# Kernel optimization log

Hardware: AMD Instinct MI355X
Metric: run time of the kernel (lower is better)

## Reference

```python
"""Hybrid bidirectional GLA + HGRN2 backbone layer for a latent diffusion / flow-matching generator.

Inputs:  x (BATCH, SEQ, D_MODEL) noisy latent tokens on a GRID_W-wide row-major grid,
         c (BATCH, D_MODEL) conditioning vector (timestep + pooled condition),
         ctx (BATCH, CTX_LEN, D_MODEL) context tokens (un-noised prefix of the same trunk),
         c_ctx (D_MODEL,) learned modulation vector for context tokens, plus per-layer weights.
Output:  latent stream (BATCH, SEQ, D_MODEL) after DEPTH layers.
Each layer: macaron half-step SwiGLU FFN -> parallel head groups {bidirectional GLA, bidirectional HGRN2}
behind one combined input projection and one output projection -> macaron half-step SwiGLU FFN.
Every sub-layer is adaLN-modulated (shift/scale/gate) and closed by a DeepNorm post-LayerNorm:
x <- LN(alpha * x + w * gate * sublayer(modulate(LN0(x)))).
Context tokens use the same weights, are modulated by c_ctx, and only read context; latent scans
start from the final context state of their own direction.
"""
import jax
import jax.numpy as jnp
from jax import lax
import numpy as np

D_MODEL = 1024
BATCH = 32
SEQ = 2048
DEPTH = 1

CTX_LEN = 256
GRID_W = 64
N_SUBLAYERS = 3
D_FF = 2816
FFN_HALF = 0.5
GLA_HEADS = 4
GLA_DK = 64
GLA_DV = 128
GLA_GATE_RANK = 16
GLA_GATE_NORMALIZER = 16.0
HGRN_HEADS = 4
HGRN_DK = 128
HGRN_DV = 128
GLA_QK = GLA_HEADS * GLA_DK
GLA_V = GLA_HEADS * GLA_DV
HGRN_K = HGRN_HEADS * HGRN_DK
HGRN_V = HGRN_HEADS * HGRN_DV
MIX_WIDTH = GLA_V + HGRN_V
IN_SPLITS = (GLA_QK, GLA_QK, GLA_V, GLA_V, GLA_GATE_RANK, GLA_GATE_RANK, HGRN_K, HGRN_K, HGRN_K, HGRN_V, HGRN_V)
IN_WIDTH = sum(IN_SPLITS)
CHUNK = 32
LN_EPS = 1e-5
NORM_EPS = 1e-6
POS_THETA = 10000.0
DN_ALPHA = (2.0 * DEPTH) ** 0.25
DN_BETA = (8.0 * DEPTH) ** -0.25


def layer_norm(x, gain=None, bias=None):
    xf = x.astype(jnp.float32)
    mu = jnp.mean(xf, axis=-1, keepdims=True)
    var = jnp.mean(jnp.square(xf - mu), axis=-1, keepdims=True)
    y = (xf - mu) * lax.rsqrt(var + LN_EPS)
    if gain is not None:
        y = y * gain.astype(jnp.float32) + bias.astype(jnp.float32)
    return y.astype(x.dtype)


def modulate(x, m, i):
    return layer_norm(x) * (1.0 + m[:, 3 * i][:, None, :]) + m[:, 3 * i + 1][:, None, :]


def residual_post_norm(x, y, gate, weight, gain, bias):
    return layer_norm(DN_ALPHA * x + weight * gate[:, None, :] * y, gain, bias)


def swiglu(h, w_in, w_out):
    gate, up = jnp.split(h @ w_in, 2, axis=-1)
    return (jax.nn.silu(gate) * up) @ w_out


def sincos_2d(rows, width, dim):
    r = jnp.repeat(jnp.arange(rows), width)
    col = jnp.tile(jnp.arange(width), rows)
    quarter = dim // 4
    omega = 1.0 / POS_THETA ** (jnp.arange(quarter, dtype=jnp.float32) / quarter)

    def emb(p):
        a = p.astype(jnp.float32)[:, None] * omega[None, :]
        return jnp.concatenate([jnp.sin(a), jnp.cos(a)], axis=-1)

    return jnp.concatenate([emb(r), emb(col)], axis=-1)


def to_heads(a, n_heads):
    b, t, _ = a.shape
    return a.reshape(b, t, n_heads, -1).transpose(0, 2, 1, 3)


def from_heads(a):
    b, h, t, d = a.shape
    return a.transpose(0, 2, 1, 3).reshape(b, t, h * d)


def chunk_gated_linear_attention(q, k, v, log_f, s0):
    """One-direction gated linear recurrence in chunkwise form.
    S_t = diag(exp(log_f_t)) S_{t-1} + k_t^T v_t,  o_t = q_t S_t.
    q, k, log_f: (B, H, T, K); v: (B, H, T, V); s0: (B, H, K, V). Returns o (B, H, T, V), S_T.
    """
    bsz, nh, t, _ = q.shape
    dv = v.shape[-1]
    n_chunks = t // CHUNK

    def split(a):
        return a.astype(jnp.float32).reshape(bsz, nh, n_chunks, CHUNK, a.shape[-1]).transpose(2, 0, 1, 3, 4)

    lower_tri = jnp.tril(jnp.ones((CHUNK, CHUNK), dtype=bool))

    def step(s, blk):
        qb, kb, vb, gb = blk
        b = jnp.cumsum(gb, axis=-2)
        b_last = b[..., -1:, :]
        q_dec = qb * jnp.exp(b)
        k_inv = kb * jnp.exp(-b)
        k_tail = kb * jnp.exp(b_last - b)
        att = jnp.where(lower_tri, jnp.einsum("bhik,bhjk->bhij", q_dec, k_inv), 0.0)
        o = jnp.einsum("bhij,bhjv->bhiv", att, vb) + jnp.einsum("bhik,bhkv->bhiv", q_dec, s)
        s_new = jnp.swapaxes(jnp.exp(b_last), -1, -2) * s + jnp.einsum("bhjk,bhjv->bhkv", k_tail, vb)
        return s_new, o

    s_final, o = lax.scan(step, s0.astype(jnp.float32), (split(q), split(k), split(v), split(log_f)))
    return o.transpose(1, 2, 0, 3, 4).reshape(bsz, nh, t, dv), s_final


def bidirectional_scan(lat, ctx):
    """lat / ctx: (q, k_fwd, k_bwd, v, log_f_fwd, log_f_bwd) in (B, H, T, d) layout.
    Context scans each direction from zero; latent scans start from that direction's final context state.
    Returns latent readout (sum of directions) and context readout (context-only).
    """
    q, k_f, k_b, v, g_f, g_b = lat
    qc, kc_f, kc_b, vc, gc_f, gc_b = ctx

    def flip(a):
        return jnp.flip(a, axis=2)

    zero = jnp.zeros(qc.shape[:2] + (qc.shape[-1], vc.shape[-1]), jnp.float32)
    oc_f, sc_f = chunk_gated_linear_attention(qc, kc_f, vc, gc_f, zero)
    oc_b, sc_b = chunk_gated_linear_attention(flip(qc), flip(kc_b), flip(vc), flip(gc_b), zero)
    o_f, _ = chunk_gated_linear_attention(q, k_f, v, g_f, sc_f)
    o_b, _ = chunk_gated_linear_attention(flip(q), flip(k_b), flip(v), flip(g_b), sc_b)
    return o_f + flip(o_b), oc_f + flip(oc_b)


def mixer_features(h, w_in, a2_f, a2_b, a_bias_f, a_bias_b, lb_f, lb_b):
    split_points = np.cumsum(IN_SPLITS)[:-1].tolist()
    (g_q, g_k, g_v, g_gate, g_lr_f, g_lr_b, r_q, r_f_f, r_f_b, r_i, r_gate) = jnp.split(h @ w_in, split_points, axis=-1)

    def gla_log_decay(lr, a2, bias):
        return to_heads(jax.nn.log_sigmoid((lr @ a2 + bias).astype(jnp.float32)) / GLA_GATE_NORMALIZER, GLA_HEADS)

    def hgrn_forget(z, lb):
        f = lb + (1.0 - lb) * jax.nn.sigmoid(z.astype(jnp.float32))
        return to_heads(jnp.log(f), HGRN_HEADS), to_heads(1.0 - f, HGRN_HEADS)

    k_gla = to_heads(g_k, GLA_HEADS)
    gla = (to_heads(g_q * GLA_DK ** -0.5, GLA_HEADS), k_gla, k_gla, to_heads(g_v, GLA_HEADS),
           gla_log_decay(g_lr_f, a2_f, a_bias_f), gla_log_decay(g_lr_b, a2_b, a_bias_b))
    logf_f, k_f = hgrn_forget(r_f_f, lb_f)
    logf_b, k_b = hgrn_forget(r_f_b, lb_b)
    hgrn = (to_heads(jax.nn.silu(r_q) * HGRN_DK ** -0.5, HGRN_HEADS), k_f, k_b, to_heads(r_i, HGRN_HEADS), logf_f, logf_b)
    return gla, hgrn, g_gate, r_gate


def gated_head_norm(o, gain, gate):
    o = o * lax.rsqrt(jnp.mean(jnp.square(o), axis=-1, keepdims=True) + NORM_EPS) * gain.astype(jnp.float32)
    return from_heads(o) * jax.nn.silu(gate.astype(jnp.float32))


def token_mixer(h, hc, with_ctx_output, w_in, a2_f, a2_b, a_bias_f, a_bias_b, lb_f, lb_b, gla_gain, hgrn_gain, w_out):
    gla, hgrn, gla_gate, hgrn_gate = mixer_features(h, w_in, a2_f, a2_b, a_bias_f, a_bias_b, lb_f, lb_b)
    gla_c, hgrn_c, gla_gate_c, hgrn_gate_c = mixer_features(hc, w_in, a2_f, a2_b, a_bias_f, a_bias_b, lb_f, lb_b)
    o_gla, oc_gla = bidirectional_scan(gla, gla_c)
    o_hgrn, oc_hgrn = bidirectional_scan(hgrn, hgrn_c)

    def project(o1, g1, o2, g2):
        merged = jnp.concatenate([gated_head_norm(o1, gla_gain, g1), gated_head_norm(o2, hgrn_gain, g2)], axis=-1)
        return merged.astype(w_out.dtype) @ w_out

    y = project(o_gla, gla_gate, o_hgrn, hgrn_gate)
    yc = project(oc_gla, gla_gate_c, oc_hgrn, hgrn_gate_c) if with_ctx_output else None
    return y, yc


def trunk_layer(x, xc, m, mc, update_ctx, ln_gain, ln_bias, ffn1_w_in, ffn1_w_out, w_mix_in,
                a2_f, a2_b, a_bias_f, a_bias_b, lb_f, lb_b, gla_gain, hgrn_gain, w_mix_out, ffn2_w_in, ffn2_w_out):
    x = residual_post_norm(x, swiglu(modulate(x, m, 0), ffn1_w_in, ffn1_w_out), m[:, 2], FFN_HALF, ln_gain[0], ln_bias[0])
    xc = residual_post_norm(xc, swiglu(modulate(xc, mc, 0), ffn1_w_in, ffn1_w_out), mc[:, 2], FFN_HALF, ln_gain[0], ln_bias[0])
    y, yc = token_mixer(modulate(x, m, 1), modulate(xc, mc, 1), update_ctx, w_mix_in, a2_f, a2_b, a_bias_f, a_bias_b,
                        lb_f, lb_b, gla_gain, hgrn_gain, w_mix_out)
    x = residual_post_norm(x, y, m[:, 5], 1.0, ln_gain[1], ln_bias[1])
    x = residual_post_norm(x, swiglu(modulate(x, m, 2), ffn2_w_in, ffn2_w_out), m[:, 8], FFN_HALF, ln_gain[2], ln_bias[2])
    if update_ctx:
        xc = residual_post_norm(xc, yc, mc[:, 5], 1.0, ln_gain[1], ln_bias[1])
        xc = residual_post_norm(xc, swiglu(modulate(xc, mc, 2), ffn2_w_in, ffn2_w_out), mc[:, 8], FFN_HALF, ln_gain[2], ln_bias[2])
    return x, xc


def setup_inputs(seed: int = 0) -> dict:
    key = jax.random.key(seed)
    ks = jax.random.split(key, 24)
    f32 = jnp.float32

    def w(k, shape, fan_in, scale=1.0):
        return jax.random.normal(k, shape, f32) * (scale * fan_in ** -0.5)

    def noise(k, shape, scale):
        return jax.random.normal(k, shape, f32) * scale

    n_mod = 3 * N_SUBLAYERS
    return {
        "x": jax.random.normal(ks[0], (BATCH, SEQ, D_MODEL), f32),
        "c": jax.random.normal(ks[1], (BATCH, D_MODEL), f32),
        "ctx": jax.random.normal(ks[2], (BATCH, CTX_LEN, D_MODEL), f32),
        "c_ctx": jax.random.normal(ks[3], (D_MODEL,), f32),
        "w_ada": w(ks[4], (DEPTH, D_MODEL, n_mod * D_MODEL), D_MODEL, 0.5),
        "b_ada": noise(ks[5], (DEPTH, n_mod * D_MODEL), 0.02),
        "ln_gain": 1.0 + noise(ks[6], (DEPTH, N_SUBLAYERS, D_MODEL), 0.05),
        "ln_bias": noise(ks[7], (DEPTH, N_SUBLAYERS, D_MODEL), 0.02),
        "ffn1_w_in": w(ks[8], (DEPTH, D_MODEL, 2 * D_FF), D_MODEL),
        "ffn1_w_out": w(ks[9], (DEPTH, D_FF, D_MODEL), D_FF, DN_BETA),
        "w_mix_in": w(ks[10], (DEPTH, D_MODEL, IN_WIDTH), D_MODEL),
        "gla_a2_fwd": w(ks[11], (DEPTH, GLA_GATE_RANK, GLA_QK), GLA_GATE_RANK),
        "gla_a2_bwd": w(ks[12], (DEPTH, GLA_GATE_RANK, GLA_QK), GLA_GATE_RANK),
        "gla_a_bias_fwd": noise(ks[13], (DEPTH, GLA_QK), 0.1),
        "gla_a_bias_bwd": noise(ks[14], (DEPTH, GLA_QK), 0.1),
        "hgrn_lb_logits": noise(ks[15], (2, DEPTH + 1, HGRN_K), 0.1),
        "gla_norm_gain": 1.0 + noise(ks[16], (DEPTH, GLA_DV), 0.05),
        "hgrn_norm_gain": 1.0 + noise(ks[17], (DEPTH, HGRN_DV), 0.05),
        "w_mix_out": w(ks[18], (DEPTH, MIX_WIDTH, D_MODEL), MIX_WIDTH, DN_BETA),
        "ffn2_w_in": w(ks[19], (DEPTH, D_MODEL, 2 * D_FF), D_MODEL),
        "ffn2_w_out": w(ks[20], (DEPTH, D_FF, D_MODEL), D_FF, DN_BETA),
    }


def reference(x, c, ctx, c_ctx, w_ada, b_ada, ln_gain, ln_bias, ffn1_w_in, ffn1_w_out, w_mix_in,
              gla_a2_fwd, gla_a2_bwd, gla_a_bias_fwd, gla_a_bias_bwd, hgrn_lb_logits,
              gla_norm_gain, hgrn_norm_gain, w_mix_out, ffn2_w_in, ffn2_w_out):
    bsz, n_tok, d = x.shape
    rows = n_tok // GRID_W
    x = x + sincos_2d(rows, GRID_W, d).astype(x.dtype)[None]
    xc = ctx
    lb = jnp.cumsum(jax.nn.softmax(hgrn_lb_logits.astype(jnp.float32), axis=1), axis=1)
    n_mod = 3 * N_SUBLAYERS
    for l in range(DEPTH):
        m = (jax.nn.silu(c) @ w_ada[l] + b_ada[l]).reshape(bsz, n_mod, d)
        mc = (jax.nn.silu(c_ctx) @ w_ada[l] + b_ada[l]).reshape(1, n_mod, d)
        x, xc = trunk_layer(x, xc, m, mc, l < DEPTH - 1, ln_gain[l], ln_bias[l], ffn1_w_in[l], ffn1_w_out[l], w_mix_in[l],
                            gla_a2_fwd[l], gla_a2_bwd[l], gla_a_bias_fwd[l], gla_a_bias_bwd[l], lb[0, l], lb[1, l],
                            gla_norm_gain[l], hgrn_norm_gain[l], w_mix_out[l], ffn2_w_in[l], ffn2_w_out[l])
    return x
```

## Files before the change

kernel.hip:

```cpp
#include <hip/hip_runtime.h>
#include <hip/hip_cooperative_groups.h>
#include <cstdio>
#include <cstdint>
namespace cg = cooperative_groups;
namespace pg8 {
#define PG8_LAS __attribute__((address_space(3)))
typedef unsigned short bf16_t;
typedef short bf16x8 __attribute__((ext_vector_type(8)));
typedef float f32x4 __attribute__((ext_vector_type(4)));
typedef unsigned u32x4 __attribute__((ext_vector_type(4)));
constexpr int BM = 256, BK = 64, HALF = 128, HTB = HALF * BK * 2  , STAGE_BYTES = 8 * HTB, NXCD = 8, WGM = 8;

__host__ __device__ __forceinline__ int lds_byte(int r, int c) { const int st = (r >> 4) * 2 + (c >> 5), rr = r & 15, cc = c & 31, ob = rr * 64 + cc * 2; return st * 1024 + (ob ^ (((ob >> 9) & 1) << 5)); }
__host__ __device__ __forceinline__ void stage_rc(int b, int& R, int& C) { const int st = b / 1024, sb = b % 1024, swz = sb ^ (((sb >> 9) & 1) << 5); R = (st >> 1) * 16 + swz / 64; C = (st & 1) * 32 + (swz % 64) / 2; }
__host__ __device__ __forceinline__ int perm32(int rho) { const int n = rho >> 4, i = rho & 15; return 8 * (i >> 2) + 4 * n + (i & 3); }

struct Unit { int pm, pn; };
struct Gemm { const bf16_t* A; const bf16_t* Bt; int M, N, K; };

struct StaticOrder {
    int nM, nN, nwg, G, c;
    __host__ __device__ void init(int M, int N, int G_, int c_) { nM = M / BM; nN = N / BM; nwg = nM * nN; G = G_; c = c_; }
    __host__ __device__ bool next(int i, Unit& u) const {
        const long L = (long)i * G + c; if (L >= nwg) return false;
        int wgid = (int)L; { const int q = nwg / NXCD, r = nwg % NXCD, xcd = wgid % NXCD, off = wgid / NXCD; wgid = (xcd < r ? xcd * (q + 1) : r * (q + 1) + (xcd - r) * q) + off; }
        const int nig = WGM * nN, gid = wgid / nig, fm = gid * WGM, gsz = (nM - fm) < WGM ? (nM - fm) : WGM;
        u.pm = fm + ((wgid % nig) % gsz); u.pn = (wgid % nig) / gsz; return true;
    }
    __device__ __forceinline__ void a_ready(const Unit&) const {}
    __device__ __forceinline__ void done(const Unit&) const {}
};

__device__ __forceinline__ unsigned cvt_pk_bf16(float lo, float hi) { unsigned r; asm volatile("v_cvt_pk_bf16_f32 %0, %1, %2" : "=v"(r) : "v"(lo), "v"(hi)); return r; }
typedef float f32x2 __attribute__((ext_vector_type(2)));
__device__ __forceinline__ float silu_f(float g) { return g * __builtin_amdgcn_rcpf(1.0f + __builtin_amdgcn_exp2f(-1.44269504089f * g)); }
struct EpiBf16Plain {
    static constexpr bool PERM = true, AFTER_DRAIN = false;
    bf16_t* O; int ldc;
    __device__ __forceinline__ void operator()(const f32x4 (&acc)[2][2][4][2], const Unit& u, int wr, int wc, int fr, int fq) const {
        const int row0 = u.pm * BM + wr * 64 + fr; const int col0 = u.pn * BM + wc * 32 + 8 * fq;
#pragma unroll
        for (int ai = 0; ai < 2; ++ai)
#pragma unroll
            for (int m = 0; m < 4; ++m) { bf16_t* rowp = O + (size_t)(row0 + ai * HALF + m * 16) * ldc + col0;
#pragma unroll
                for (int bj = 0; bj < 2; ++bj) { const f32x4 v0 = acc[ai][bj][m][0], v1 = acc[ai][bj][m][1];
                    u32x4 w; w.x = cvt_pk_bf16(v0[0], v0[1]); w.y = cvt_pk_bf16(v0[2], v0[3]); w.z = cvt_pk_bf16(v1[0], v1[1]); w.w = cvt_pk_bf16(v1[2], v1[3]);
                    *(u32x4*)(rowp + bj * HALF) = w; } }
    }
};
struct EpiBf16Blk {
    static constexpr bool PERM = true, AFTER_DRAIN = false;
    bf16_t* O; int Mrows;
    __device__ __forceinline__ void operator()(const f32x4 (&acc)[2][2][4][2], const Unit& u, int wr, int wc, int fr, int fq) const {
        const int row0 = u.pm * BM + wr * 64 + fr; const int col0 = wc * 32 + 8 * fq;
#pragma unroll
        for (int ai = 0; ai < 2; ++ai)
#pragma unroll
            for (int m = 0; m < 4; ++m) {
#pragma unroll
                for (int bj = 0; bj < 2; ++bj) { const f32x4 v0 = acc[ai][bj][m][0], v1 = acc[ai][bj][m][1];
                    u32x4 w; w.x = cvt_pk_bf16(v0[0], v0[1]); w.y = cvt_pk_bf16(v0[2], v0[3]); w.z = cvt_pk_bf16(v1[0], v1[1]); w.w = cvt_pk_bf16(v1[2], v1[3]);
                    *(u32x4*)(O + ((size_t)(2 * u.pn + bj) * Mrows + (row0 + ai * HALF + m * 16)) * 128 + col0) = w; } }
    }
};
struct EpiFeat {
    static constexpr bool PERM = true, AFTER_DRAIN = false;
    bf16_t* O; int Mrows; const float* oml;
    __device__ __forceinline__ void operator()(const f32x4 (&acc)[2][2][4][2], const Unit& u, int wr, int wc, int fr, int fq) const {
        const int row0 = u.pm * BM + wr * 64 + fr; const int col0 = wc * 32 + 8 * fq; const int pn = u.pn;
        const int mode = pn == 0 ? 1 : ((pn == 6 || pn == 7) ? 2 : ((pn >= 8 && pn <= 11) ? 3 : ((pn == 4 || pn == 5 || pn == 14 || pn == 15) ? 4 : 0)));
        const float* omp = oml + (pn >= 10 ? 512 : 0) + (pn & 1) * 256 + col0;
#pragma unroll
        for (int ai = 0; ai < 2; ++ai)
#pragma unroll
            for (int m = 0; m < 4; ++m) {
#pragma unroll
                for (int bj = 0; bj < 2; ++bj) { f32x4 v0 = acc[ai][bj][m][0], v1 = acc[ai][bj][m][1];
                    if (mode == 1) { v0 = v0 * 0.125f; v1 = v1 * 0.125f; }
                    else if (mode == 2) {
#pragma unroll
                        for (int e = 0; e < 4; ++e) { v0[e] = silu_f(v0[e]) * 0.08838834764831845f; v1[e] = silu_f(v1[e]) * 0.08838834764831845f; } }
                    else if (mode == 4) {
#pragma unroll
                        for (int e = 0; e < 4; ++e) { v0[e] = silu_f(v0[e]); v1[e] = silu_f(v1[e]); } }
                    else if (mode == 3) { const f32x4 o0 = *(const f32x4*)(omp + bj * HALF), o1 = *(const f32x4*)(omp + bj * HALF + 4);
#pragma unroll
                        for (int e = 0; e < 4; ++e) { v0[e] = o0[e] * __builtin_amdgcn_rcpf(1.0f + __builtin_amdgcn_exp2f(1.44269504089f * v0[e]));
                                                      v1[e] = o1[e] * __builtin_amdgcn_rcpf(1.0f + __builtin_amdgcn_exp2f(1.44269504089f * v1[e])); } }
                    u32x4 w; w.x = cvt_pk_bf16(v0[0], v0[1]); w.y = cvt_pk_bf16(v0[2], v0[3]); w.z = cvt_pk_bf16(v1[0], v1[1]); w.w = cvt_pk_bf16(v1[2], v1[3]);
                    *(u32x4*)(O + ((size_t)(2 * pn + bj) * Mrows + (row0 + ai * HALF + m * 16)) * 128 + col0) = w; } }
    }
};
struct EpiSwiGLU {
    static constexpr bool PERM = true, AFTER_DRAIN = false;
    bf16_t* O; int ldc;
    __device__ __forceinline__ void operator()(const f32x4 (&acc)[2][2][4][2], const Unit& u, int wr, int wc, int fr, int fq) const {
        const int row0 = u.pm * BM + wr * 64 + fr; const int col0 = u.pn * HALF + wc * 32 + 8 * fq;
#pragma unroll
        for (int ai = 0; ai < 2; ++ai)
#pragma unroll
            for (int m = 0; m < 4; ++m) { bf16_t* rowp = O + (size_t)(row0 + ai * HALF + m * 16) * ldc + col0;
                const f32x4 g0 = acc[ai][0][m][0], g1 = acc[ai][0][m][1], u0 = acc[ai][1][m][0], u1 = acc[ai][1][m][1];
                u32x4 w;
                w.x = cvt_pk_bf16(silu_f(g0[0]) * u0[0], silu_f(g0[1]) * u0[1]); w.y = cvt_pk_bf16(silu_f(g0[2]) * u0[2], silu_f(g0[3]) * u0[3]);
                w.z = cvt_pk_bf16(silu_f(g1[0]) * u1[0], silu_f(g1[1]) * u1[1]); w.w = cvt_pk_bf16(silu_f(g1[2]) * u1[2], silu_f(g1[3]) * u1[3]);
                *(u32x4*)rowp = w; }
    }
};
struct EpiResid {
    static constexpr bool PERM = false, AFTER_DRAIN = false;
    float* Xlat; float* Xctx; const float* mtab; int gate_idx; float w; float alpha;
    __device__ __forceinline__ void operator()(const f32x4 (&acc)[2][2][4][2], const Unit& u, int wr, int wc, int fr, int fq) const {
        const bool lat = u.pm < 256; const int b = lat ? (u.pm >> 3) : 32;
        const float* g = mtab + ((size_t)b * 9 + gate_idx) * 1024;
        float* X = lat ? Xlat + (size_t)u.pm * BM * 1024 : Xctx + (size_t)(u.pm - 256) * BM * 1024;
        const int col0 = u.pn * BM + wc * 32 + 4 * fq;
#pragma unroll
        for (int bj = 0; bj < 2; ++bj)
#pragma unroll
            for (int n = 0; n < 2; ++n) { const int col = col0 + bj * HALF + n * 16; f32x4 gv = *(const f32x4*)(g + col); gv = gv * w;
#pragma unroll
                for (int ai = 0; ai < 2; ++ai)
#pragma unroll
                    for (int m = 0; m < 4; ++m) { float* p = X + (size_t)(ai * HALF + wr * 64 + m * 16 + fr) * 1024 + col;
                        const f32x4 xv = *(const f32x4*)p; *(f32x4*)p = xv * alpha + gv * acc[ai][bj][m][n]; } }
    }
};
template <class Epi, class Sched, bool ALIGN_EPI = false, bool SP2 = false>
__device__ __forceinline__ void gemm_phase(PG8_LAS unsigned char* lds, const Gemm g, const Sched& S, const Epi& E) {
    const int tid = threadIdx.x, wid = __builtin_amdgcn_readfirstlane(tid >> 6), lane = tid & 63, wr = wid >> 2, wc = wid & 3, fr = lane & 15, fq = lane >> 4;
    const int K = g.K, nt = K / BK;
    unsigned voffA[2], voffB[2];
#pragma unroll
    for (int i = 0; i < 2; ++i) { int R, C; stage_rc(tid * 16 + i * 8192, R, C); const int Rb = Epi::PERM ? ((R & ~31) + perm32(R & 31)) : R;
        voffA[i] = (unsigned)(R * K + C) * 2u; voffB[i] = (unsigned)(Rb * K + C) * 2u; }
    const size_t kstep = (size_t)(BK * 2);
    const size_t hstep = (size_t)HALF * K * 2;
    const size_t tstep = 2 * hstep;
    const unsigned ldsw = (unsigned)wid * 1024u;
    const int aoff = lds_byte(wr * 64 + fr, fq * 8), boff = lds_byte(wc * 32 + fr, fq * 8);
#define PG8_SA(b, h) (((b) * 2 + (h)) * HTB)
#define PG8_SB(b, h) ((4 + (b) * 2 + (h)) * HTB)
#define PG8_STAGE(bufoff, gbase, voff) do { _Pragma("unroll") for (int _i = 0; _i < 2; ++_i) \
        __builtin_amdgcn_global_load_lds((const unsigned*)((const char*)(gbase) + (voff)[_i]), (PG8_LAS unsigned*)(lds + (bufoff) + ldsw + _i * 8192), 16, 0, 0); } while (0)
#define PG8_LDA(dst, b, h) do { _Pragma("unroll") for (int m = 0; m < 4; ++m) _Pragma("unroll") for (int k = 0; k < 2; ++k) dst[m][k] = *(const PG8_LAS bf16x8*)(lds + PG8_SA(b, h) + aoff + m * 2048 + k * 1024); } while (0)
#define PG8_LDB(dst, b, h) do { _Pragma("unroll") for (int n = 0; n < 2; ++n) _Pragma("unroll") for (int k = 0; k < 2; ++k) dst[n][k] = *(const PG8_LAS bf16x8*)(lds + PG8_SB(b, h) + boff + n * 2048 + k * 1024); } while (0)
#define PG8_MMA(ai, bj, At, Bt) do { __builtin_amdgcn_s_setprio(1); _Pragma("unroll") for (int m = 0; m < 4; ++m) _Pragma("unroll") for (int n = 0; n < 2; ++n) _Pragma("unroll") for (int k = 0; k < 2; ++k) \
        acc[ai][bj][m][n] = __builtin_amdgcn_mfma_f32_16x16x32_bf16(Bt[n][k], At[m][k], acc[ai][bj][m][n], 0, 0, 0); __builtin_amdgcn_s_setprio(0); } while (0)
#define PG8_WAIT_V(n) asm volatile("s_waitcnt vmcnt(" #n ")" ::: "memory")
#define PG8_WAIT_L(n) asm volatile("s_waitcnt lgkmcnt(" #n ")" ::: "memory")
#define PG8_BAR __builtin_amdgcn_s_barrier()
#define PG8_SCHED __builtin_amdgcn_sched_barrier(0)
    Unit cur, nxt; int ui = 0;
    if (!S.next(0, cur)) return;
    f32x4 acc[2][2][4][2];
#pragma unroll
    for (int a = 0; a < 2; ++a)
#pragma unroll
        for (int b = 0; b < 2; ++b)
#pragma unroll
            for (int m = 0; m < 4; ++m)
#pragma unroll
                for (int n = 0; n < 2; ++n) acc[a][b][m][n] = (f32x4){0.f, 0.f, 0.f, 0.f};
    bf16x8 At[4][2], B0[2][2], B1[2][2];
    const char* cA = (const char*)g.A + (size_t)cur.pm * tstep; const char* cB = (const char*)g.Bt + (size_t)cur.pn * tstep;
    S.a_ready(cur);
    if constexpr (SP2) {
        PG8_STAGE(PG8_SB(0, 0), cB, voffB); PG8_STAGE(PG8_SB(0, 1), cB + hstep, voffB); PG8_STAGE(PG8_SA(0, 0), cA, voffA); PG8_STAGE(PG8_SA(0, 1), cA + hstep, voffA);
        if (wr == 1) PG8_BAR;
        PG8_WAIT_V(2); PG8_BAR;
        PG8_STAGE(PG8_SB(1, 0), cB + kstep, voffB); PG8_STAGE(PG8_SA(1, 0), cA + kstep, voffA); PG8_STAGE(PG8_SB(1, 1), cB + hstep + kstep, voffB);
        PG8_WAIT_V(6); PG8_BAR;
    } else {
        PG8_STAGE(PG8_SB(0, 0), cB, voffB); PG8_STAGE(PG8_SA(0, 0), cA, voffA); PG8_STAGE(PG8_SB(0, 1), cB + hstep, voffB); PG8_STAGE(PG8_SA(0, 1), cA + hstep, voffA);
        if (wr == 1) PG8_BAR;
        PG8_WAIT_V(4); PG8_BAR;
        PG8_STAGE(PG8_SB(1, 0), cB + kstep, voffB); PG8_STAGE(PG8_SA(1, 0), cA + kstep, voffA); PG8_STAGE(PG8_SB(1, 1), cB + hstep + kstep, voffB);
        PG8_WAIT_V(6); PG8_BAR;
    }
    for (;;) {
        const bool has_next = S.next(ui + 1, nxt);
        const char* nA = has_next ? (const char*)g.A + (size_t)nxt.pm * tstep : cA; const char* nB = has_next ? (const char*)g.Bt + (size_t)nxt.pn * tstep : cB;
        for (int t = 0; t < nt; t += 2) {
            const bool last = (t == nt - 2);
            const char* a1 = cA + (size_t)(t + 1) * kstep;
            const char* a2 = last ? nA : cA + (size_t)(t + 2) * kstep; const char* b2 = last ? nB : cB + (size_t)(t + 2) * kstep;
            const char* a3 = a2 + kstep; const char* b3 = b2 + kstep;
            if (last && has_next) S.a_ready(nxt);
            if constexpr (SP2) {
            PG8_LDB(B0, 0, 0); PG8_LDB(B1, 0, 1); PG8_SCHED; PG8_LDA(At, 0, 0); PG8_STAGE(PG8_SA(1, 1), a1 + hstep, voffA);
            PG8_WAIT_V(8); PG8_WAIT_L(0); PG8_BAR; PG8_MMA(0, 0, At, B0); PG8_MMA(0, 1, At, B1); PG8_BAR; PG8_SCHED;
            PG8_LDA(At, 0, 1); PG8_STAGE(PG8_SB(0, 0), b2, voffB); PG8_STAGE(PG8_SB(0, 1), b2 + hstep, voffB); PG8_STAGE(PG8_SA(0, 0), a2, voffA);
            PG8_WAIT_V(8); PG8_WAIT_L(0); PG8_BAR; PG8_MMA(1, 0, At, B0); PG8_MMA(1, 1, At, B1); PG8_BAR; PG8_SCHED;
            PG8_LDB(B0, 1, 0); PG8_LDB(B1, 1, 1); PG8_SCHED; PG8_LDA(At, 1, 0); PG8_STAGE(PG8_SA(0, 1), a2 + hstep, voffA);
            PG8_WAIT_V(8); PG8_WAIT_L(0); PG8_BAR; PG8_MMA(0, 0, At, B0); PG8_MMA(0, 1, At, B1); PG8_BAR; PG8_SCHED;
            PG8_LDA(At, 1, 1); PG8_STAGE(PG8_SB(1, 0), b3, voffB); PG8_STAGE(PG8_SB(1, 1), b3 + hstep, voffB); PG8_STAGE(PG8_SA(1, 0), a3, voffA);
            PG8_WAIT_V(8); PG8_WAIT_L(0); PG8_BAR; PG8_MMA(1, 0, At, B0); PG8_MMA(1, 1, At, B1); PG8_BAR; PG8_SCHED;
            } else {
            PG8_LDB(B0, 0, 0); PG8_SCHED; PG8_LDA(At, 0, 0); PG8_STAGE(PG8_SA(1, 1), a1 + hstep, voffA);
            PG8_WAIT_L(8); PG8_BAR; PG8_WAIT_L(0); PG8_MMA(0, 0, At, B0); PG8_BAR; PG8_SCHED;
            PG8_LDB(B1, 0, 1); PG8_STAGE(PG8_SB(0, 0), b2, voffB);
            PG8_BAR; PG8_WAIT_L(0); PG8_MMA(0, 1, At, B1); PG8_BAR;
            PG8_LDA(At, 0, 1); PG8_STAGE(PG8_SA(0, 0), a2, voffA);
            PG8_BAR; PG8_WAIT_L(0); PG8_MMA(1, 0, At, B0); PG8_BAR; PG8_SCHED;
            PG8_STAGE(PG8_SB(0, 1), b2 + hstep, voffB);
            PG8_WAIT_V(6); PG8_BAR; PG8_MMA(1, 1, At, B1); PG8_BAR;
            PG8_LDB(B0, 1, 0); PG8_SCHED; PG8_LDA(At, 1, 0); PG8_STAGE(PG8_SA(0, 1), a2 + hstep, voffA);
            PG8_WAIT_L(8); PG8_BAR; PG8_WAIT_L(0); PG8_MMA(0, 0, At, B0); PG8_BAR; PG8_SCHED;
            PG8_LDB(B1, 1, 1); PG8_STAGE(PG8_SB(1, 0), b3, voffB);
            PG8_BAR; PG8_WAIT_L(0); PG8_MMA(0, 1, At, B1); PG8_BAR;
            PG8_LDA(At, 1, 1); PG8_STAGE(PG8_SA(1, 0), a3, voffA);
            PG8_BAR; PG8_WAIT_L(0); PG8_MMA(1, 0, At, B0); PG8_BAR; PG8_SCHED;
            PG8_STAGE(PG8_SB(1, 1), b3 + hstep, voffB);
            PG8_WAIT_V(6); PG8_BAR; PG8_MMA(1, 1, At, B1); PG8_BAR;
            }
        }
        if constexpr (ALIGN_EPI) { if (wr == 0) PG8_BAR; }
        if constexpr (!Epi::AFTER_DRAIN) { E(acc, cur, wr, wc, fr, fq); S.done(cur); }
        if (!has_next) break;
#pragma unroll
        for (int a = 0; a < 2; ++a)
#pragma unroll
            for (int b = 0; b < 2; ++b)
#pragma unroll
                for (int m = 0; m < 4; ++m)
#pragma unroll
                    for (int n = 0; n < 2; ++n) acc[a][b][m][n] = (f32x4){0.f, 0.f, 0.f, 0.f};
        cur = nxt; cA = nA; cB = nB; ++ui;
        if constexpr (ALIGN_EPI) { if (wr == 1) PG8_BAR; }
    }
    PG8_WAIT_V(0);
    if constexpr (!ALIGN_EPI) { if (wr == 0) PG8_BAR; }
    PG8_BAR;
    if constexpr (Epi::AFTER_DRAIN) { E.fused(acc, cur, wr, wc, fr, fq, lds, wid, lane); S.done(cur); }
#undef PG8_SA
#undef PG8_SB
#undef PG8_STAGE
#undef PG8_LDA
#undef PG8_LDB
#undef PG8_MMA
#undef PG8_WAIT_V
#undef PG8_WAIT_L
#undef PG8_BAR
#undef PG8_SCHED
}
}

#define LAS __attribute__((address_space(3)))
typedef unsigned short bf16;
typedef float f32x4 __attribute__((ext_vector_type(4)));
typedef float f32x16 __attribute__((ext_vector_type(16)));
typedef short bf16x8 __attribute__((ext_vector_type(8)));
typedef short s16x4 __attribute__((ext_vector_type(4)));
typedef unsigned u32x4 __attribute__((ext_vector_type(4)));
typedef unsigned u32x2 __attribute__((ext_vector_type(2)));

constexpr int D = 1024, NB = 32, T = 2048, TC = 256, DFF = 2816;
constexpr int MLAT = NB * T, MCTX = NB * TC, MALL = MLAT + MCTX;
constexpr int FW = 4352;
constexpr int GQ = 0, GK = 256, GV = 512, GG = 1024, HQ = 1536, HFF = 2048, HFB = 2560, HI = 3072, HG = 3584, LRF = 4096, LRB = 4112;
constexpr float LN_EPS = 1e-5f, NORM_EPS = 1e-6f;
constexpr float DN_ALPHA = 1.189207115002721f;
constexpr size_t MiB = 1u << 20;
constexpr size_t WS_M = 0, WS_TAB = 2 * MiB, WS_W1IN = 3 * MiB, WS_W1OUT = 14 * MiB, WS_WMIX = 20 * MiB, WS_WMO = 29 * MiB, WS_W2IN = 31 * MiB, WS_W2OUT = 42 * MiB,
                 WS_XC = 48 * MiB, WS_H = 80 * MiB, WS_OB = 224 * MiB, WS_FEAT = 352 * MiB, WS_END = 964 * MiB;
constexpr int LDS_BYTES = 147456;

struct Args {
    const float *x, *c, *ctx, *c_ctx, *w_ada, *b_ada, *ln_gain, *ln_bias, *ffn1_w_in, *ffn1_w_out, *w_mix_in, *a2_f, *a2_b, *abias_f, *abias_b, *lb_logits,
                *gla_gain, *hgrn_gain, *w_mix_out, *ffn2_w_in, *ffn2_w_out;
    float* out; unsigned char* ws; int ph_lo, ph_hi;
};

__device__ __forceinline__ unsigned f2bf(float f) { unsigned u = __builtin_bit_cast(unsigned, f); return (u + 0x7fffu + ((u >> 16) & 1u)) >> 16; }
__device__ __forceinline__ unsigned pk2(float lo, float hi) { return f2bf(lo) | (f2bf(hi) << 16); }
__device__ __forceinline__ float bf2f(unsigned short v) { return __builtin_bit_cast(float, (unsigned)v << 16); }
__device__ __forceinline__ float wave_sum(float v) {
#pragma unroll
    for (int o = 1; o < 64; o <<= 1) v += __shfl_xor(v, o);
    return v;
}
#define LDS_WAIT() asm volatile("s_waitcnt lgkmcnt(0)" ::: "memory")

__device__ __forceinline__ int remap_row(int kind, int n) {
    if (kind == 1) { const int half = n >= DFF ? 1 : 0, j = n - half * DFF; return 256 * (j >> 7) + 128 * half + (j & 127); }
    if (kind == 2) { return n < 1536 ? n : (n < 1568 ? 4096 + (n - 1536) : n - 32); }
    return n;
}
__device__ __forceinline__ void p0_transpose_item(const float* W, int K, int N, bf16* WT, int kind, LAS float* scr, int item, int lane) {
    const int nblk = N / 32, kb = item / nblk, nb = item % nblk, k0 = 64 * kb, n0 = 32 * nb;
    const int r0 = remap_row(kind, n0);
#pragma unroll 8
    for (int i = 0; i < 32; ++i) { const int kk = 2 * i + (lane >> 5); scr[kk * 33 + (lane & 31)] = W[(size_t)(k0 + kk) * N + n0 + (lane & 31)]; }
    LDS_WAIT(); asm volatile("" ::: "memory");
    const int c = lane & 7;
#pragma unroll
    for (int j = 0; j < 4; ++j) { const int n = (lane >> 3) + 8 * j; const LAS float* s = scr + (8 * c) * 33 + n;
        u32x4 o; o.x = pk2(s[0 * 33], s[1 * 33]); o.y = pk2(s[2 * 33], s[3 * 33]); o.z = pk2(s[4 * 33], s[5 * 33]); o.w = pk2(s[6 * 33], s[7 * 33]);
        *(u32x4*)(WT + (size_t)(r0 + n) * K + k0 + 8 * c) = o; }
    LDS_WAIT(); asm volatile("" ::: "memory");
}
__device__ __forceinline__ void p0_prologue(const Args& a, LAS unsigned char* lds) {
    const int tid = threadIdx.x, lane = tid & 63, wave = tid >> 6;
    const int G = gridDim.x, gw = blockIdx.x * 8 + wave, NGW = G * 8;
    unsigned char* ws = a.ws;
    {
        LAS float* scr = (LAS float*)(lds + wave * 16384);
        constexpr int I_IN = (D / 64) * (2 * DFF / 32), I_OUT = (DFF / 64) * (D / 32), I_MIX = (D / 64) * (4128 / 32), I_MO = (D / 64) * (D / 32);
        constexpr int NITEMS = 2 * I_IN + 2 * I_OUT + I_MIX + I_MO;
        for (int it = gw; it < NITEMS; it += NGW) {
            int r = it;
            if (r < I_IN) { p0_transpose_item(a.ffn1_w_in, D, 2 * DFF, (bf16*)(ws + WS_W1IN), 1, scr, r, lane); continue; } r -= I_IN;
            if (r < I_IN) { p0_transpose_item(a.ffn2_w_in, D, 2 * DFF, (bf16*)(ws + WS_W2IN), 1, scr, r, lane); continue; } r -= I_IN;
            if (r < I_OUT) { p0_transpose_item(a.ffn1_w_out, DFF, D, (bf16*)(ws + WS_W1OUT), 0, scr, r, lane); continue; } r -= I_OUT;
            if (r < I_OUT) { p0_transpose_item(a.ffn2_w_out, DFF, D, (bf16*)(ws + WS_W2OUT), 0, scr, r, lane); continue; } r -= I_OUT;
            if (r < I_MIX) { p0_transpose_item(a.w_mix_in, D, 4128, (bf16*)(ws + WS_WMIX), 2, scr, r, lane); continue; } r -= I_MIX;
            p0_transpose_item(a.w_mix_out, D, D, (bf16*)(ws + WS_WMO), 0, scr, r, lane);
        }
        u32x4* z = (u32x4*)((bf16*)(ws + WS_WMIX) + (size_t)4128 * D);
        for (int i = blockIdx.x * 512 + tid; i < 224 * D / 8; i += G * 512) z[i] = (u32x4){0u, 0u, 0u, 0u};
        float* tab = (float*)(ws + WS_TAB);
        for (int i = blockIdx.x * 512 + tid; i < 64 * 256; i += G * 512) { const int p = i >> 8, q = i & 255;
            const float omega = 1.0f / powf(10000.0f, (float)q * (1.0f / 256.0f)); const float ang = (float)p * omega;
            tab[p * 512 + q] = sinf(ang); tab[p * 512 + 256 + q] = cosf(ang); }
    }
    {
        float* oml = (float*)(ws + WS_TAB + 256 * 1024);
        for (int i = blockIdx.x * 512 + tid; i < 1024; i += G * 512) { const int dr = i >> 9, k = i & 511; const float l0 = a.lb_logits[dr * 1024 + k], l1 = a.lb_logits[dr * 1024 + 512 + k];
            oml[i] = 1.0f - 1.0f / (1.0f + expf(l1 - l0)); }
    }
    __syncthreads();
    for (int item = blockIdx.x; item < 9216 / 64; item += G) {
        LAS float* sc = (LAS float*)lds;
        for (int i = tid; i < 33 * 1024; i += 512) { const float v = i < 32 * 1024 ? a.c[i] : a.c_ctx[i - 32 * 1024]; sc[i] = v / (1.0f + __expf(-v)); }
        __syncthreads();
        float acc[33];
#pragma unroll
        for (int b = 0; b < 33; ++b) acc[b] = 0.f;
        const int n = item * 64 + lane;
        for (int k = wave * 128; k < wave * 128 + 128; ++k) { const float wv = a.w_ada[(size_t)k * 9216 + n];
#pragma unroll
            for (int b = 0; b < 33; ++b) acc[b] += sc[b * 1024 + k] * wv; }
        __syncthreads();
        LAS float* red = (LAS float*)lds;
#pragma unroll
        for (int b = 0; b < 33; ++b) red[(wave * 33 + b) * 64 + lane] = acc[b];
        __syncthreads();
        float* mt = (float*)(ws + WS_M);
        for (int i = tid; i < 33 * 64; i += 512) { const int b = i >> 6, l = i & 63; float s = 0.f;
#pragma unroll
            for (int w = 0; w < 8; ++w) s += red[(w * 33 + b) * 64 + l];
            mt[(size_t)b * 9216 + item * 64 + l] = s + a.b_ada[item * 64 + l]; }
        __syncthreads();
    }
}

template <int MODE>
__device__ __forceinline__ void ln_pass(const Args& a, int sub, int li, int nrows) {
    const int tid = threadIdx.x, lane = tid & 63, wave = tid >> 6;
    const int gw = blockIdx.x * 8 + wave, NGW = gridDim.x * 8;
    const float* mt = (const float*)(a.ws + WS_M);
    const float* tab = (const float*)(a.ws + WS_TAB);
    float* xc = (float*)(a.ws + WS_XC);
    bf16* H = (bf16*)(a.ws + WS_H);
    for (int r = gw; r < nrows; r += NGW) {
        const bool lat = r < MLAT; const int b = lat ? (r >> 11) : 32;
        float* Xrow = lat ? a.out + (size_t)r * D : xc + (size_t)(r - MLAT) * D;
        f32x4 v[4];
        if (MODE == 0) {
            const float* src = lat ? a.x + (size_t)r * D : a.ctx + (size_t)(r - MLAT) * D;
#pragma unroll
            for (int j = 0; j < 4; ++j) v[j] = *((const f32x4*)src + lane + 64 * j);
            if (lat) { const int t = r & 2047; const float* tr = tab + (t >> 6) * 512; const float* tcl = tab + (t & 63) * 512;
                v[0] += *((const f32x4*)tr + lane); v[1] += *((const f32x4*)tr + lane + 64); v[2] += *((const f32x4*)tcl + lane); v[3] += *((const f32x4*)tcl + lane + 64); }
#pragma unroll
            for (int j = 0; j < 4; ++j) *((f32x4*)Xrow + lane + 64 * j) = v[j];
        } else {
            float s = 0.f;
#pragma unroll
            for (int j = 0; j < 4; ++j) { v[j] = *((const f32x4*)Xrow + lane + 64 * j); s += (v[j].x + v[j].y) + (v[j].z + v[j].w); }
            const float mean = wave_sum(s) * (1.f / D); float s2 = 0.f;
#pragma unroll
            for (int j = 0; j < 4; ++j) { v[j] = v[j] - mean; s2 += (v[j].x * v[j].x + v[j].y * v[j].y) + (v[j].z * v[j].z + v[j].w * v[j].w); }
            const float rstd = 1.f / sqrtf(wave_sum(s2) * (1.f / D) + LN_EPS);
            const float* gn = a.ln_gain + li * D; const float* bs = a.ln_bias + li * D;
#pragma unroll
            for (int j = 0; j < 4; ++j) { const f32x4 g4 = *((const f32x4*)gn + lane + 64 * j), b4 = *((const f32x4*)bs + lane + 64 * j); v[j] = v[j] * rstd * g4 + b4; *((f32x4*)Xrow + lane + 64 * j) = v[j]; }
        }
        if (MODE != 2) {
            float s = 0.f;
#pragma unroll
            for (int j = 0; j < 4; ++j) s += (v[j].x + v[j].y) + (v[j].z + v[j].w);
            const float mean = wave_sum(s) * (1.f / D); float s2 = 0.f;
#pragma unroll
            for (int j = 0; j < 4; ++j) { v[j] = v[j] - mean; s2 += (v[j].x * v[j].x + v[j].y * v[j].y) + (v[j].z * v[j].z + v[j].w * v[j].w); }
            const float rstd = 1.f / sqrtf(wave_sum(s2) * (1.f / D) + LN_EPS);
            const float* m0 = mt + ((size_t)b * 9 + 3 * sub) * D; const float* m1 = m0 + D;
            u32x2* o8 = (u32x2*)(H + (size_t)r * D) + lane;
#pragma unroll
            for (int j = 0; j < 4; ++j) { const f32x4 s4 = *((const f32x4*)m0 + lane + 64 * j), t4 = *((const f32x4*)m1 + lane + 64 * j);
                const f32x4 h = v[j] * rstd * (s4 + 1.0f) + t4; u32x2 w; w.x = pk2(h.x, h.y); w.y = pk2(h.z, h.w); o8[64 * j] = w; }
        }
    }
}
__device__ __forceinline__ float silu_q(float g) { return g * __builtin_amdgcn_rcpf(1.0f + __expf(-g)); }

#define BAR_LDS() do { asm volatile("s_waitcnt lgkmcnt(0)" ::: "memory"); __builtin_amdgcn_s_barrier(); asm volatile("" ::: "memory"); } while (0)
#define MFMA32(a_, b_, c_) __builtin_amdgcn_mfma_f32_32x32x16_bf16((a_), (b_), (c_), 0, 0, 0)
typedef float f32x2_t __attribute__((ext_vector_type(2)));
typedef __bf16 bf16x2_t __attribute__((ext_vector_type(2)));
__device__ __forceinline__ unsigned cvtpk(float lo, float hi) { f32x2_t v = {lo, hi}; bf16x2_t b = __builtin_convertvector(v, bf16x2_t); return __builtin_bit_cast(unsigned, b); }
__device__ __forceinline__ bf16x8 pack8(const f32x16& x, int s) {
    u32x4 p; p.x = cvtpk(x[8 * s], x[8 * s + 1]); p.y = cvtpk(x[8 * s + 2], x[8 * s + 3]); p.z = cvtpk(x[8 * s + 4], x[8 * s + 5]); p.w = cvtpk(x[8 * s + 6], x[8 * s + 7]);
    return __builtin_bit_cast(bf16x8, p);
}
__device__ __forceinline__ int scan_base(int s, int dir, int b) {
    if (s < 8) return MLAT + b * TC + 32 * (dir ? 7 - s : s);
    return b * T + 32 * (dir ? 63 - (s - 8) : s - 8);
}
__device__ __forceinline__ const bf16* fptr(const bf16* F, int col, size_t row) { return F + ((size_t)(col >> 7) * MALL + row) * 128 + (col & 127); }
template <int DK>
__device__ __forceinline__ void scan_item(const Args& a, LAS unsigned char* lds, const int b, const int head) {
    constexpr bool HGR = (DK == 128);
    constexpr int TPT = DK / 8, NG = 32 / TPT, QS = DK + 8, TS = 40;
    constexpr int VS = 136;
    constexpr int OFF_QD = 0, OFF_KI = OFF_QD + 32 * QS * 2, OFF_KT = OFF_KI + 32 * QS * 2, OFF_VT = OFF_KT + DK * TS * 2, OFF_DEC = OFF_VT + 128 * TS * 2,
                  OFF_CS = OFF_DEC + DK * 4, OFF_SSQ = OFF_CS + NG * DK * 4, OFF_RQ = OFF_SSQ + 512, OFF_RK = OFF_RQ + 32 * QS * 2, OFF_RV = OFF_RK + 32 * QS * 2,
                  OFF_RL = OFF_RV + 32 * VS * 2, DIRB = 67584;
    static_assert(OFF_RL + 32 * 16 * 2 <= DIRB && 2 * DIRB <= LDS_BYTES, "scan LDS map");
    const int tid = threadIdx.x, lane = tid & 63, wave = tid >> 6, dir = wave >> 2, dvq = wave & 3, gt = tid & 255;
    const int l31 = lane & 31, h = lane >> 5;
    LAS unsigned char* L = lds + dir * DIRB;
    LAS bf16* QD = (LAS bf16*)(L + OFF_QD); LAS bf16* KI = (LAS bf16*)(L + OFF_KI); LAS bf16* KT = (LAS bf16*)(L + OFF_KT); LAS bf16* VT = (LAS bf16*)(L + OFF_VT);
    LAS float* DEC = (LAS float*)(L + OFF_DEC); LAS float* CS = (LAS float*)(L + OFF_CS); LAS float* SSQ = (LAS float*)(L + OFF_SSQ);
    LAS bf16* RQ = (LAS bf16*)(L + OFF_RQ); LAS bf16* RK = (LAS bf16*)(L + OFF_RK); LAS bf16* RV = (LAS bf16*)(L + OFF_RV); LAS bf16* RL = (LAS bf16*)(L + OFF_RL);
    const bf16* F = (const bf16*)(a.ws + WS_FEAT);
    bf16* OB = (bf16*)(a.ws + WS_OB); bf16* MG = (bf16*)(a.ws + WS_H);
    const int c = gt % DK, tg = gt / DK;
    const int vn = gt & 127, vth = gt >> 7;
    float lbv = 0.f, abias = 0.f; float a2c[16];
#pragma unroll
    for (int r = 0; r < 16; ++r) a2c[r] = 0.f;
    if (HGR) { const float* lg = a.lb_logits + dir * 1024 + head * 128 + c; lbv = 1.0f / (1.0f + __expf(lg[512] - lg[0])); }
    else { const float* a2 = dir ? a.a2_b : a.a2_f;
#pragma unroll
        for (int r = 0; r < 16; ++r) a2c[r] = a2[r * 256 + head * 64 + c];
        abias = (dir ? a.abias_b : a.abias_f)[head * 64 + c]; }
    const int qcol0 = HGR ? HQ + head * 128 : GQ + head * 64;
    const int kcol0 = HGR ? (dir ? HFB : HFF) + head * 128 : GK + head * 64;
    const int vcol0 = (HGR ? HI : GV) + head * 128;
    const int lrcol = dir ? LRB : LRF;
    const int gcol = (HGR ? HG : GG) + head * 128;
    const int mcol = (HGR ? 512 : 0) + head * 128;
    const float* gain = HGR ? a.hgrn_gain : a.gla_gain;
    const float qscale = HGR ? 0.08838834764831845f : 0.125f;

    f32x4 gnv[4];
#pragma unroll
    for (int g4 = 0; g4 < 4; ++g4) gnv[g4] = *(const f32x4*)(gain + 32 * dvq + 8 * g4 + 4 * h);
    f32x16 S[DK / 32];
#pragma unroll
    for (int t = 0; t < DK / 32; ++t)
#pragma unroll
        for (int r = 0; r < 16; ++r) S[t][r] = 0.f;

    constexpr int NVQ = DK / 64, VPR = DK / 8;
    u32x4 Rq[NVQ], Rk[NVQ], Rv[2], Rl = (u32x4){0u, 0u, 0u, 0u};
#define SCAN_LOAD(s_) do { const int base_ = scan_base((s_), dir, b); \
        _Pragma("unroll") for (int i = 0; i < NVQ; ++i) { const int vid = gt + 256 * i, ti = vid / VPR, cv = vid % VPR; const size_t row = (size_t)(base_ + (dir ? 31 - ti : ti)); \
            Rq[i] = *(const u32x4*)fptr(F, qcol0 + 8 * cv, row); Rk[i] = *(const u32x4*)fptr(F, kcol0 + 8 * cv, row); } \
        _Pragma("unroll") for (int i = 0; i < 2; ++i) { const int vid = gt + 256 * i, ti = vid >> 4, cv = vid & 15; const size_t row = (size_t)(base_ + (dir ? 31 - ti : ti)); \
            Rv[i] = *(const u32x4*)fptr(F, vcol0 + 8 * cv, row); } \
        if (!HGR && gt < 64) { const int ti = gt >> 1; const size_t row = (size_t)(base_ + (dir ? 31 - ti : ti)); Rl = *(const u32x4*)fptr(F, lrcol + 8 * (gt & 1), row); } } while (0)
#define SCAN_STORE_RAW() do { \
        _Pragma("unroll") for (int i = 0; i < NVQ; ++i) { const int vid = gt + 256 * i, ti = vid / VPR, cv = vid % VPR; *(LAS u32x4*)(RQ + ti * QS + 8 * cv) = Rq[i]; *(LAS u32x4*)(RK + ti * QS + 8 * cv) = Rk[i]; } \
        _Pragma("unroll") for (int i = 0; i < 2; ++i) { const int vid = gt + 256 * i, ti = vid >> 4, cv = vid & 15; *(LAS u32x4*)(RV + ti * VS + 8 * cv) = Rv[i]; } \
        if (!HGR && gt < 64) *(LAS u32x4*)(RL + (gt >> 1) * 16 + 8 * (gt & 1)) = Rl; } while (0)
    SCAN_LOAD(0);
    SCAN_STORE_RAW();
    __syncthreads();
    for (int s = 0; s < 72; ++s) {
        const bool is_out = s >= 8, second = s >= 40;
        const int base = scan_base(s, dir, b);
        const size_t orow = (size_t)(base + (dir ? 31 - l31 : l31));
        u32x2 pob[4], pgt[4];
#pragma unroll
        for (int g4 = 0; g4 < 4; ++g4) { pob[g4] = (u32x2){0u, 0u}; pgt[g4] = (u32x2){0u, 0u}; }
        if (is_out && second) {
#pragma unroll
            for (int g4 = 0; g4 < 4; ++g4) { const int vc = 32 * dvq + 8 * g4 + 4 * h;
                pob[g4] = *(const u32x2*)(OB + ((size_t)(mcol >> 7) * MLAT + orow) * 128 + vc); pgt[g4] = *(const u32x2*)fptr(F, gcol + vc, orow); }
        }
        if (s + 1 < 72) SCAN_LOAD(s + 1);
        float bl[TPT], qv[TPT], kv[TPT]; float run = HGR ? 1.f : 0.f;
#pragma unroll
        for (int i = 0; i < TPT; ++i) {
            const int ti = tg * TPT + i;
            const float q = bf2f(RQ[ti * QS + c]), k = bf2f(RK[ti * QS + c]);
            if (HGR) { run *= (1.0f - k); }
            else { float z = abias;
                u32x4 rl[2]; rl[0] = *(const LAS u32x4*)(RL + ti * 16); rl[1] = *(const LAS u32x4*)(RL + ti * 16 + 8);
#pragma unroll
                for (int w = 0; w < 4; ++w) { const unsigned u0 = rl[w >> 1][(w & 1) * 2], u1 = rl[w >> 1][(w & 1) * 2 + 1];
                    z += __builtin_bit_cast(float, u0 << 16) * a2c[4 * w] + __builtin_bit_cast(float, u0 & 0xffff0000u) * a2c[4 * w + 1]
                       + __builtin_bit_cast(float, u1 << 16) * a2c[4 * w + 2] + __builtin_bit_cast(float, u1 & 0xffff0000u) * a2c[4 * w + 3]; }
                run += (fminf(z, 0.f) - __logf(1.0f + __expf(-fabsf(z)))) * 0.0625f; }
            bl[i] = run; qv[i] = q; kv[i] = k;
        }
        CS[tg * DK + c] = run;
        { u32x4 w0, w1; unsigned short rv[16];
#pragma unroll
          for (int i = 0; i < 16; ++i) rv[i] = RV[(16 * vth + i) * VS + vn];
          w0.x = rv[0] | ((unsigned)rv[1] << 16); w0.y = rv[2] | ((unsigned)rv[3] << 16); w0.z = rv[4] | ((unsigned)rv[5] << 16); w0.w = rv[6] | ((unsigned)rv[7] << 16);
          w1.x = rv[8] | ((unsigned)rv[9] << 16); w1.y = rv[10] | ((unsigned)rv[11] << 16); w1.z = rv[12] | ((unsigned)rv[13] << 16); w1.w = rv[14] | ((unsigned)rv[15] << 16);
          *(LAS u32x4*)(VT + vn * TS + 16 * vth) = w0; *(LAS u32x4*)(VT + vn * TS + 16 * vth + 8) = w1; }
        BAR_LDS();
        float prefix = HGR ? 1.f : 0.f, btot = HGR ? 1.f : 0.f;
#pragma unroll
        for (int t = 0; t < NG; ++t) { const float v = CS[t * DK + c]; if (HGR) { btot *= v; if (t < tg) prefix *= v; } else { btot += v; if (t < tg) prefix += v; } }
        const float dec = HGR ? btot : __expf(btot);
        unsigned ktp[TPT / 2];
#pragma unroll
        for (int i = 0; i < TPT; i += 2) {
            const float e0 = HGR ? prefix * bl[i] : __expf(prefix + bl[i]), e1 = HGR ? prefix * bl[i + 1] : __expf(prefix + bl[i + 1]);
            const float ki0 = kv[i] * __builtin_amdgcn_rcpf(e0), ki1 = kv[i + 1] * __builtin_amdgcn_rcpf(e1);
            if (is_out) { const int ti = tg * TPT + i;
                const unsigned wq = cvtpk(qv[i] * e0, qv[i + 1] * e1), wk = cvtpk(ki0, ki1);
                QD[ti * QS + c] = (bf16)(wq & 0xffffu); QD[(ti + 1) * QS + c] = (bf16)(wq >> 16);
                KI[ti * QS + c] = (bf16)(wk & 0xffffu); KI[(ti + 1) * QS + c] = (bf16)(wk >> 16); }
            ktp[i >> 1] = cvtpk(ki0 * dec, ki1 * dec);
        }
#pragma unroll
        for (int i = 0; i < TPT / 8; ++i) { u32x4 w; w.x = ktp[4 * i]; w.y = ktp[4 * i + 1]; w.z = ktp[4 * i + 2]; w.w = ktp[4 * i + 3]; *(LAS u32x4*)(KT + c * TS + tg * TPT + 8 * i) = w; }
        if (tg == 0) DEC[c] = dec;
        BAR_LDS();
        f32x16 OT;
#pragma unroll
        for (int r = 0; r < 16; ++r) OT[r] = 0.f;
        if (is_out) {
            f32x16 accT;
#pragma unroll
            for (int r = 0; r < 16; ++r) accT[r] = 0.f;
#pragma unroll
            for (int s2 = 0; s2 < DK / 16; ++s2) {
                const bf16x8 ka = *(const LAS bf16x8*)(KI + l31 * QS + 16 * s2 + 8 * h);
                const bf16x8 qb = *(const LAS bf16x8*)(QD + l31 * QS + 16 * s2 + 8 * h);
                accT = MFMA32(ka, qb, accT);
            }
#pragma unroll
            for (int r = 0; r < 16; ++r) { const int j = (r & 3) + 8 * (r >> 2) + 4 * h; if (j > l31) accT[r] = 0.f; }
#pragma unroll
            for (int u = 0; u < 2; ++u) {
                const bf16x8 ab = pack8(accT, u);
                const s16x4 lo = *(const LAS s16x4*)(VT + (32 * dvq + l31) * TS + 16 * u + 4 * h);
                const s16x4 hi = *(const LAS s16x4*)(VT + (32 * dvq + l31) * TS + 16 * u + 8 + 4 * h);
                const bf16x8 va = __builtin_shufflevector(lo, hi, 0, 1, 2, 3, 4, 5, 6, 7);
                OT = MFMA32(va, ab, OT);
            }
#pragma unroll
            for (int t = 0; t < DK / 32; ++t)
#pragma unroll
                for (int u = 0; u < 2; ++u) {
                    const bf16x8 sa = pack8(S[t], u);
                    const s16x4 lo = *(const LAS s16x4*)(QD + l31 * QS + 32 * t + 16 * u + 4 * h);
                    const s16x4 hi = *(const LAS s16x4*)(QD + l31 * QS + 32 * t + 16 * u + 8 + 4 * h);
                    const bf16x8 qb = __builtin_shufflevector(lo, hi, 0, 1, 2, 3, 4, 5, 6, 7);
                    OT = MFMA32(sa, qb, OT);
                }
        }
#pragma unroll
        for (int t = 0; t < DK / 32; ++t) {
#pragma unroll
            for (int g4 = 0; g4 < 4; ++g4) { const f32x4 d4 = *(const LAS f32x4*)(DEC + 32 * t + 8 * g4 + 4 * h);
                S[t][4 * g4] *= d4.x; S[t][4 * g4 + 1] *= d4.y; S[t][4 * g4 + 2] *= d4.z; S[t][4 * g4 + 3] *= d4.w; }
#pragma unroll
            for (int u = 0; u < 2; ++u) {
                const bf16x8 ka = *(const LAS bf16x8*)(KT + (32 * t + l31) * TS + 16 * u + 8 * h);
                const bf16x8 vb = *(const LAS bf16x8*)(VT + (32 * dvq + l31) * TS + 16 * u + 8 * h);
                S[t] = MFMA32(ka, vb, S[t]);
            }
        }
        if (is_out) {
            const size_t row = orow;
            if (!second) {
#pragma unroll
                for (int g4 = 0; g4 < 4; ++g4) { u32x2 w; w.x = cvtpk(OT[4 * g4], OT[4 * g4 + 1]); w.y = cvtpk(OT[4 * g4 + 2], OT[4 * g4 + 3]);
                    *(u32x2*)(OB + ((size_t)(mcol >> 7) * MLAT + row) * 128 + 32 * dvq + 8 * g4 + 4 * h) = w; }
            } else {
                float ss = 0.f;
#pragma unroll
                for (int g4 = 0; g4 < 4; ++g4) { const u32x2 w = pob[g4];
                    OT[4 * g4] += __builtin_bit_cast(float, w.x << 16); OT[4 * g4 + 1] += __builtin_bit_cast(float, w.x & 0xffff0000u);
                    OT[4 * g4 + 2] += __builtin_bit_cast(float, w.y << 16); OT[4 * g4 + 3] += __builtin_bit_cast(float, w.y & 0xffff0000u); }
#pragma unroll
                for (int r = 0; r < 16; ++r) ss += OT[r] * OT[r];
                ss += __shfl_xor(ss, 32);
                if (h == 0) SSQ[dvq * 32 + l31] = ss;
                BAR_LDS();
                const float tot = (SSQ[l31] + SSQ[32 + l31]) + (SSQ[64 + l31] + SSQ[96 + l31]);
                const float rs = 1.0f / sqrtf(tot * (1.0f / 128.0f) + NORM_EPS);
#pragma unroll
                for (int g4 = 0; g4 < 4; ++g4) { const int vc = 32 * dvq + 8 * g4 + 4 * h;
                    const u32x2 gw = pgt[g4]; const f32x4 gn = gnv[g4];
                    const float y0 = OT[4 * g4] * rs * gn.x * __builtin_bit_cast(float, gw.x << 16), y1 = OT[4 * g4 + 1] * rs * gn.y * __builtin_bit_cast(float, gw.x & 0xffff0000u);
                    const float y2 = OT[4 * g4 + 2] * rs * gn.z * __builtin_bit_cast(float, gw.y << 16), y3 = OT[4 * g4 + 3] * rs * gn.w * __builtin_bit_cast(float, gw.y & 0xffff0000u);
                    u32x2 w; w.x = cvtpk(y0, y1); w.y = cvtpk(y2, y3);
                    *(u32x2*)(MG + row * D + mcol + vc) = w; }
            }
        }
        if (s + 1 < 72) SCAN_STORE_RAW();
        __syncthreads();
    }
#undef SCAN_LOAD
#undef SCAN_STORE_RAW
}

__global__ void __launch_bounds__(512, 2) mega(Args a) {
    extern __shared__ __attribute__((aligned(16))) unsigned char lds_raw[];
    LAS unsigned char* lds = (LAS unsigned char*)lds_raw;
    cg::grid_group grid = cg::this_grid();
    unsigned char* ws = a.ws;
    const int lo = a.ph_lo, hi = a.ph_hi;
#define IN(k) (lo <= (k) && (k) < hi)
#define SEAM(k) do { if (IN(k) && IN((k) + 1)) grid.sync(); } while (0)
    float* xc = (float*)(ws + WS_XC); const float* mt = (const float*)(ws + WS_M);
    pg8::bf16_t* H = (pg8::bf16_t*)(ws + WS_H); pg8::bf16_t* HID = (pg8::bf16_t*)(ws + WS_FEAT); pg8::bf16_t* FEAT = (pg8::bf16_t*)(ws + WS_FEAT);
    const int G = gridDim.x, cu = blockIdx.x;

    if (IN(0)) p0_prologue(a, lds);
    SEAM(0);
    if (IN(1)) ln_pass<0>(a, 0, 0, MALL);
    SEAM(1);
    if (IN(2)) { pg8::Gemm g{H, (const pg8::bf16_t*)(ws + WS_W1IN), MALL, 2 * DFF, D}; pg8::StaticOrder S; S.init(MALL, 2 * DFF, G, cu);
        pg8::EpiSwiGLU E{HID, DFF}; pg8::gemm_phase<pg8::EpiSwiGLU, pg8::StaticOrder, true, true>(lds, g, S, E); }
    SEAM(2);
    if (IN(3)) { pg8::Gemm g{HID, (const pg8::bf16_t*)(ws + WS_W1OUT), MALL, D, DFF}; pg8::StaticOrder S; S.init(MALL, D, G, cu);
        pg8::EpiResid E{a.out, xc, mt, 2, 0.5f, DN_ALPHA}; pg8::gemm_phase<pg8::EpiResid, pg8::StaticOrder, true, true>(lds, g, S, E); }
    SEAM(3);
    if (IN(4)) ln_pass<1>(a, 1, 0, MALL);
    SEAM(4);
    if (IN(5)) { pg8::Gemm g{H, (const pg8::bf16_t*)(ws + WS_WMIX), MALL, FW, D}; pg8::StaticOrder S; S.init(MALL, FW, G, cu);
        pg8::EpiFeat E{FEAT, MALL, (const float*)(ws + WS_TAB + 256 * 1024)}; pg8::gemm_phase<pg8::EpiFeat, pg8::StaticOrder, true, true>(lds, g, S, E); }
    SEAM(5);
    if (IN(6)) {
        if (cu < 256) { const int item = cu; const int b = item >> 3, grp = (item >> 2) & 1, head = item & 3;
            if (grp) scan_item<128>(a, lds, b, head); else scan_item<64>(a, lds, b, head); }
    }
    SEAM(6);
    if (IN(7)) { pg8::Gemm g{H, (const pg8::bf16_t*)(ws + WS_WMO), MLAT, D, D}; pg8::StaticOrder S; S.init(MLAT, D, G, cu);
        pg8::EpiResid E{a.out, xc, mt, 5, 1.0f, DN_ALPHA}; pg8::gemm_phase<pg8::EpiResid, pg8::StaticOrder, true, true>(lds, g, S, E); }
    SEAM(7);
    if (IN(8)) ln_pass<1>(a, 2, 1, MLAT);
    SEAM(8);
    if (IN(9)) { pg8::Gemm g{H, (const pg8::bf16_t*)(ws + WS_W2IN), MLAT, 2 * DFF, D}; pg8::StaticOrder S; S.init(MLAT, 2 * DFF, G, cu);
        pg8::EpiSwiGLU E{HID, DFF}; pg8::gemm_phase<pg8::EpiSwiGLU, pg8::StaticOrder, true, true>(lds, g, S, E); }
    SEAM(9);
    if (IN(10)) { pg8::Gemm g{HID, (const pg8::bf16_t*)(ws + WS_W2OUT), MLAT, D, DFF}; pg8::StaticOrder S; S.init(MLAT, D, G, cu);
        pg8::EpiResid E{a.out, xc, mt, 8, 0.5f, DN_ALPHA}; pg8::gemm_phase<pg8::EpiResid, pg8::StaticOrder, true, true>(lds, g, S, E); }
    SEAM(10);
    if (IN(11)) ln_pass<2>(a, 0, 2, MLAT);
#undef IN
#undef SEAM
}

extern "C" void kernel_launch(void* const* d_in, const int* in_sizes, int n_in, void* d_out, int out_size, void* d_ws, size_t ws_size, hipStream_t stream) {
    static int grid = 0;
    if (grid == 0) {
        if (n_in != 21 || out_size != MLAT * D || ws_size < WS_END) { fprintf(stderr, "kernel_launch: unexpected shapes: n_in %d out %d ws %zu (need %zu)\n", n_in, out_size, ws_size, (size_t)WS_END); grid = -1; return; }
        int dev = 0, cus = 0, per_cu = 0;
        (void)hipGetDevice(&dev); (void)hipDeviceGetAttribute(&cus, hipDeviceAttributeMultiprocessorCount, dev);
        (void)hipFuncSetAttribute((const void*)mega, hipFuncAttributeMaxDynamicSharedMemorySize, LDS_BYTES);
        (void)hipOccupancyMaxActiveBlocksPerMultiprocessor(&per_cu, (const void*)mega, 512, LDS_BYTES);
        (void)hipGetLastError();
        grid = cus > 0 ? cus : 256; if (grid < 256) fprintf(stderr, "kernel_launch: this kernel needs >= 256 CUs (scan phase: one item per workgroup)\n");
        if (per_cu < 1) fprintf(stderr, "kernel_launch: occupancy query reports %d blocks per CU\n", per_cu);
    }
    if (grid < 0) return;
    Args a{};
    const float** p = (const float**)&a;
    for (int i = 0; i < 21; ++i) p[i] = (const float*)d_in[i];
    a.out = (float*)d_out; a.ws = (unsigned char*)d_ws; a.ph_lo = 0; a.ph_hi = 12;
    void* args[] = {&a};
    hipError_t e = hipLaunchCooperativeKernel((void*)mega, dim3(grid), dim3(512), args, LDS_BYTES, stream);
    if (e != hipSuccess) fprintf(stderr, "cooperative launch failed: %s (grid %d)\n", hipGetErrorString(e), grid);
}
```

Before: 4.389 ms.

## Fuse post-LN and positional add into residual epilogues, restructure scan MFMA schedule

The LN passes no longer write the normalized fp32 residual back. They store per-row mean/rstd, and the following residual GEMM epilogue applies the normalization, gain and bias on the fly, or adds the sincos positional table for the first FFN. The intent is to remove full fp32 read/write passes over the residual stream. The scan kernel is also reworked: the low-rank gate is computed with an MFMA into LDS, the gain moves to LDS, MFMA loads are batched ahead of compute, and most per-step full barriers become LDS-only barriers. The feature buffer gets padded row offsets per batch, and the LN pass processes two rows per wave to expose more memory parallelism.

Result: faster. 4.299 ms (-2.1%).

```diff
diff --git a/kernel.hip b/kernel.hip
--- a/kernel.hip
+++ b/kernel.hip
@@ -68,7 +68,7 @@
     static constexpr bool PERM = true, AFTER_DRAIN = false;
     bf16_t* O; int Mrows; const float* oml;
     __device__ __forceinline__ void operator()(const f32x4 (&acc)[2][2][4][2], const Unit& u, int wr, int wc, int fr, int fq) const {
-        const int row0 = u.pm * BM + wr * 64 + fr; const int col0 = wc * 32 + 8 * fq; const int pn = u.pn;
+        const int row0 = u.pm * BM + wr * 64 + fr + (u.pm < 256 ? (u.pm >> 3) * 36 : 1152); const int col0 = wc * 32 + 8 * fq; const int pn = u.pn;
         const int mode = pn == 0 ? 1 : ((pn == 6 || pn == 7) ? 2 : ((pn >= 8 && pn <= 11) ? 3 : ((pn == 4 || pn == 5 || pn == 14 || pn == 15) ? 4 : 0)));
         const float* omp = oml + (pn >= 10 ? 512 : 0) + (pn & 1) * 256 + col0;
 #pragma unroll
@@ -110,21 +110,30 @@
 };
 struct EpiResid {
     static constexpr bool PERM = false, AFTER_DRAIN = false;
-    float* Xlat; float* Xctx; const float* mtab; int gate_idx; float w; float alpha;
+    float* Xlat; float* Xctx; const float* mtab; int gate_idx; float w; float alpha; const float* srcLat; const float* srcCtx; const float* tab;
+    const float* stats; const float* lng; const float* lnb;
     __device__ __forceinline__ void operator()(const f32x4 (&acc)[2][2][4][2], const Unit& u, int wr, int wc, int fr, int fq) const {
         const bool lat = u.pm < 256; const int b = lat ? (u.pm >> 3) : 32;
         const float* g = mtab + ((size_t)b * 9 + gate_idx) * 1024;
-        float* X = lat ? Xlat + (size_t)u.pm * BM * 1024 : Xctx + (size_t)(u.pm - 256) * BM * 1024;
+        const size_t toff = lat ? (size_t)u.pm * BM * 1024 : (size_t)(u.pm - 256) * BM * 1024;
+        float* X = (lat ? Xlat : Xctx) + toff;
+        const float* R = srcLat ? (lat ? srcLat : srcCtx) + toff : X;
+        const bool addpos = srcLat != nullptr && lat;
         const int col0 = u.pn * BM + wc * 32 + 4 * fq;
 #pragma unroll
         for (int bj = 0; bj < 2; ++bj)
 #pragma unroll
             for (int n = 0; n < 2; ++n) { const int col = col0 + bj * HALF + n * 16; f32x4 gv = *(const f32x4*)(g + col); gv = gv * w;
+                f32x4 lg4 = (f32x4){1.f, 1.f, 1.f, 1.f}, lb4 = (f32x4){0.f, 0.f, 0.f, 0.f};
+                if (stats) { lg4 = *(const f32x4*)(lng + col); lb4 = *(const f32x4*)(lnb + col); }
 #pragma unroll
                 for (int ai = 0; ai < 2; ++ai)
 #pragma unroll
-                    for (int m = 0; m < 4; ++m) { float* p = X + (size_t)(ai * HALF + wr * 64 + m * 16 + fr) * 1024 + col;
-                        const f32x4 xv = *(const f32x4*)p; *(f32x4*)p = xv * alpha + gv * acc[ai][bj][m][n]; } }
+                    for (int m = 0; m < 4; ++m) { const int rl = ai * HALF + wr * 64 + m * 16 + fr;
+                        f32x4 xv = *(const f32x4*)(R + (size_t)rl * 1024 + col);
+                        if (stats) { const f32x2 st = *(const f32x2*)(stats + 2 * ((size_t)u.pm * BM + rl)); xv = (xv - st.x) * st.y * lg4 + lb4; }
+                        if (addpos) { const int t = (u.pm * BM + rl) & 2047; xv += *(const f32x4*)(tab + (u.pn < 2 ? (t >> 6) * 512 + col : (t & 63) * 512 + col - 512)); }
+                        *(f32x4*)(X + (size_t)rl * 1024 + col) = xv * alpha + gv * acc[ai][bj][m][n]; } }
     }
 };
 template <class Epi, class Sched, bool ALIGN_EPI = false, bool SP2 = false>
@@ -258,13 +267,15 @@
 
 constexpr int D = 1024, NB = 32, T = 2048, TC = 256, DFF = 2816;
 constexpr int MLAT = NB * T, MCTX = NB * TC, MALL = MLAT + MCTX;
+constexpr int FMROWS = 75008;
 constexpr int FW = 4352;
 constexpr int GQ = 0, GK = 256, GV = 512, GG = 1024, HQ = 1536, HFF = 2048, HFB = 2560, HI = 3072, HG = 3584, LRF = 4096, LRB = 4112;
 constexpr float LN_EPS = 1e-5f, NORM_EPS = 1e-6f;
 constexpr float DN_ALPHA = 1.189207115002721f;
 constexpr size_t MiB = 1u << 20;
 constexpr size_t WS_M = 0, WS_TAB = 2 * MiB, WS_W1IN = 3 * MiB, WS_W1OUT = 14 * MiB, WS_WMIX = 20 * MiB, WS_WMO = 29 * MiB, WS_W2IN = 31 * MiB, WS_W2OUT = 42 * MiB,
-                 WS_XC = 48 * MiB, WS_H = 80 * MiB, WS_OB = 224 * MiB, WS_FEAT = 352 * MiB, WS_END = 964 * MiB;
+                 WS_XC = 48 * MiB, WS_H = 80 * MiB, WS_OB = 224 * MiB, WS_FEAT = 352 * MiB, WS_END = 976 * MiB;
+constexpr size_t WS_STATS = WS_TAB + 384 * 1024;
 constexpr int LDS_BYTES = 147456;
 
 struct Args {
@@ -357,51 +368,67 @@
 }
 
 template <int MODE>
+__device__ __forceinline__ void ln_load(const Args& a, int r, int lane, f32x4 (&v)[4]) {
+    const bool lat = r < MLAT;
+    if (MODE == 0) {
+        const float* src = lat ? a.x + (size_t)r * D : a.ctx + (size_t)(r - MLAT) * D;
+#pragma unroll
+        for (int j = 0; j < 4; ++j) v[j] = *((const f32x4*)src + lane + 64 * j);
+    } else {
+        const float* Xrow = lat ? a.out + (size_t)r * D : (const float*)(a.ws + WS_XC) + (size_t)(r - MLAT) * D;
+#pragma unroll
+        for (int j = 0; j < 4; ++j) v[j] = *((const f32x4*)Xrow + lane + 64 * j);
+    }
+}
+template <int MODE>
+__device__ __forceinline__ void ln_finish(const Args& a, int sub, int li, int r, int lane, f32x4 (&v)[4]) {
+    const float* mt = (const float*)(a.ws + WS_M);
+    const float* tab = (const float*)(a.ws + WS_TAB);
+    bf16* H = (bf16*)(a.ws + WS_H);
+    const bool lat = r < MLAT; const int b = lat ? (r >> 11) : 32;
+    float* Xrow = lat ? a.out + (size_t)r * D : (float*)(a.ws + WS_XC) + (size_t)(r - MLAT) * D;
+    if (MODE == 0) {
+        if (lat) { const int t = r & 2047; const float* tr = tab + (t >> 6) * 512; const float* tcl = tab + (t & 63) * 512;
+            v[0] += *((const f32x4*)tr + lane); v[1] += *((const f32x4*)tr + lane + 64); v[2] += *((const f32x4*)tcl + lane); v[3] += *((const f32x4*)tcl + lane + 64); }
+    } else {
+        float s = 0.f;
+#pragma unroll
+        for (int j = 0; j < 4; ++j) s += (v[j].x + v[j].y) + (v[j].z + v[j].w);
+        const float mean = wave_sum(s) * (1.f / D); float s2 = 0.f;
+#pragma unroll
+        for (int j = 0; j < 4; ++j) { v[j] = v[j] - mean; s2 += (v[j].x * v[j].x + v[j].y * v[j].y) + (v[j].z * v[j].z + v[j].w * v[j].w); }
+        const float rstd = 1.f / sqrtf(wave_sum(s2) * (1.f / D) + LN_EPS);
+        const float* gn = a.ln_gain + li * D; const float* bs = a.ln_bias + li * D;
+#pragma unroll
+        for (int j = 0; j < 4; ++j) { const f32x4 g4 = *((const f32x4*)gn + lane + 64 * j), b4 = *((const f32x4*)bs + lane + 64 * j); v[j] = v[j] * rstd * g4 + b4; if (MODE == 2) *((f32x4*)Xrow + lane + 64 * j) = v[j]; }
+        if (MODE == 1 && lane == 0) { float* st = (float*)(a.ws + WS_STATS) + 2 * (size_t)r; st[0] = mean; st[1] = rstd; }
+    }
+    if (MODE != 2) {
+        float s = 0.f;
+#pragma unroll
+        for (int j = 0; j < 4; ++j) s += (v[j].x + v[j].y) + (v[j].z + v[j].w);
+        const float mean = wave_sum(s) * (1.f / D); float s2 = 0.f;
+#pragma unroll
+        for (int j = 0; j < 4; ++j) { v[j] = v[j] - mean; s2 += (v[j].x * v[j].x + v[j].y * v[j].y) + (v[j].z * v[j].z + v[j].w * v[j].w); }
+        const float rstd = 1.f / sqrtf(wave_sum(s2) * (1.f / D) + LN_EPS);
+        const float* m0 = mt + ((size_t)b * 9 + 3 * sub) * D; const float* m1 = m0 + D;
+        u32x2* o8 = (u32x2*)(H + (size_t)r * D) + lane;
+#pragma unroll
+        for (int j = 0; j < 4; ++j) { const f32x4 s4 = *((const f32x4*)m0 + lane + 64 * j), t4 = *((const f32x4*)m1 + lane + 64 * j);
+            const f32x4 h = v[j] * rstd * (s4 + 1.0f) + t4; u32x2 w; w.x = pk2(h.x, h.y); w.y = pk2(h.z, h.w); o8[64 * j] = w; }
+    }
+}
+template <int MODE>
 __device__ __forceinline__ void ln_pass(const Args& a, int sub, int li, int nrows) {
     const int tid = threadIdx.x, lane = tid & 63, wave = tid >> 6;
     const int gw = blockIdx.x * 8 + wave, NGW = gridDim.x * 8;
-    const float* mt = (const float*)(a.ws + WS_M);
-    const float* tab = (const float*)(a.ws + WS_TAB);
-    float* xc = (float*)(a.ws + WS_XC);
-    bf16* H = (bf16*)(a.ws + WS_H);
-    for (int r = gw; r < nrows; r += NGW) {
-        const bool lat = r < MLAT; const int b = lat ? (r >> 11) : 32;
-        float* Xrow = lat ? a.out + (size_t)r * D : xc + (size_t)(r - MLAT) * D;
-        f32x4 v[4];
-        if (MODE == 0) {
-            const float* src = lat ? a.x + (size_t)r * D : a.ctx + (size_t)(r - MLAT) * D;
-#pragma unroll
-            for (int j = 0; j < 4; ++j) v[j] = *((const f32x4*)src + lane + 64 * j);
-            if (lat) { const int t = r & 2047; const float* tr = tab + (t >> 6) * 512; const float* tcl = tab + (t & 63) * 512;
-                v[0] += *((const f32x4*)tr + lane); v[1] += *((const f32x4*)tr + lane + 64); v[2] += *((const f32x4*)tcl + lane); v[3] += *((const f32x4*)tcl + lane + 64); }
-#pragma unroll
-            for (int j = 0; j < 4; ++j) *((f32x4*)Xrow + lane + 64 * j) = v[j];
-        } else {
-            float s = 0.f;
-#pragma unroll
-            for (int j = 0; j < 4; ++j) { v[j] = *((const f32x4*)Xrow + lane + 64 * j); s += (v[j].x + v[j].y) + (v[j].z + v[j].w); }
-            const float mean = wave_sum(s) * (1.f / D); float s2 = 0.f;
-#pragma unroll
-            for (int j = 0; j < 4; ++j) { v[j] = v[j] - mean; s2 += (v[j].x * v[j].x + v[j].y * v[j].y) + (v[j].z * v[j].z + v[j].w * v[j].w); }
-            const float rstd = 1.f / sqrtf(wave_sum(s2) * (1.f / D) + LN_EPS);
-            const float* gn = a.ln_gain + li * D; const float* bs = a.ln_bias + li * D;
-#pragma unroll
-            for (int j = 0; j < 4; ++j) { const f32x4 g4 = *((const f32x4*)gn + lane + 64 * j), b4 = *((const f32x4*)bs + lane + 64 * j); v[j] = v[j] * rstd * g4 + b4; *((f32x4*)Xrow + lane + 64 * j) = v[j]; }
-        }
-        if (MODE != 2) {
-            float s = 0.f;
-#pragma unroll
-            for (int j = 0; j < 4; ++j) s += (v[j].x + v[j].y) + (v[j].z + v[j].w);
-            const float mean = wave_sum(s) * (1.f / D); float s2 = 0.f;
-#pragma unroll
-            for (int j = 0; j < 4; ++j) { v[j] = v[j] - mean; s2 += (v[j].x * v[j].x + v[j].y * v[j].y) + (v[j].z * v[j].z + v[j].w * v[j].w); }
-            const float rstd = 1.f / sqrtf(wave_sum(s2) * (1.f / D) + LN_EPS);
-            const float* m0 = mt + ((size_t)b * 9 + 3 * sub) * D; const float* m1 = m0 + D;
-            u32x2* o8 = (u32x2*)(H + (size_t)r * D) + lane;
-#pragma unroll
-            for (int j = 0; j < 4; ++j) { const f32x4 s4 = *((const f32x4*)m0 + lane + 64 * j), t4 = *((const f32x4*)m1 + lane + 64 * j);
-                const f32x4 h = v[j] * rstd * (s4 + 1.0f) + t4; u32x2 w; w.x = pk2(h.x, h.y); w.y = pk2(h.z, h.w); o8[64 * j] = w; }
-        }
+    for (int r = gw; r < nrows; r += 2 * NGW) {
+        const int r2 = r + NGW; const bool two = r2 < nrows;
+        f32x4 va[4], vb[4];
+        ln_load<MODE>(a, r, lane, va);
+        if (two) ln_load<MODE>(a, r2, lane, vb);
+        ln_finish<MODE>(a, sub, li, r, lane, va);
+        if (two) ln_finish<MODE>(a, sub, li, r2, lane, vb);
     }
 }
 __device__ __forceinline__ float silu_q(float g) { return g * __builtin_amdgcn_rcpf(1.0f + __expf(-g)); }
@@ -419,7 +446,7 @@
     if (s < 8) return MLAT + b * TC + 32 * (dir ? 7 - s : s);
     return b * T + 32 * (dir ? 63 - (s - 8) : s - 8);
 }
-__device__ __forceinline__ const bf16* fptr(const bf16* F, int col, size_t row) { return F + ((size_t)(col >> 7) * MALL + row) * 128 + (col & 127); }
+__device__ __forceinline__ const bf16* fptr(const bf16* F, int col, size_t row) { return F + ((size_t)(col >> 7) * FMROWS + row) * 128 + (col & 127); }
 template <int DK>
 __device__ __forceinline__ void scan_item(const Args& a, LAS unsigned char* lds, const int b, const int head) {
     constexpr bool HGR = (DK == 128);
@@ -427,25 +454,28 @@
     constexpr int VS = 136;
     constexpr int OFF_QD = 0, OFF_KI = OFF_QD + 32 * QS * 2, OFF_KT = OFF_KI + 32 * QS * 2, OFF_VT = OFF_KT + DK * TS * 2, OFF_DEC = OFF_VT + 128 * TS * 2,
                   OFF_CS = OFF_DEC + DK * 4, OFF_SSQ = OFF_CS + NG * DK * 4, OFF_RQ = OFF_SSQ + 512, OFF_RK = OFF_RQ + 32 * QS * 2, OFF_RV = OFF_RK + 32 * QS * 2,
-                  OFF_RL = OFF_RV + 32 * VS * 2, DIRB = 67584;
-    static_assert(OFF_RL + 32 * 16 * 2 <= DIRB && 2 * DIRB <= LDS_BYTES, "scan LDS map");
+                  OFF_RL = OFF_RV + 32 * VS * 2, OFF_ZL = OFF_RL + 32 * 16 * 2, DIRB = 68608;
+    static_assert((HGR ? OFF_ZL : OFF_ZL + 32 * 64 * 4) <= DIRB - 512 && 2 * DIRB <= LDS_BYTES, "scan LDS map");
     const int tid = threadIdx.x, lane = tid & 63, wave = tid >> 6, dir = wave >> 2, dvq = wave & 3, gt = tid & 255;
     const int l31 = lane & 31, h = lane >> 5;
     LAS unsigned char* L = lds + dir * DIRB;
     LAS bf16* QD = (LAS bf16*)(L + OFF_QD); LAS bf16* KI = (LAS bf16*)(L + OFF_KI); LAS bf16* KT = (LAS bf16*)(L + OFF_KT); LAS bf16* VT = (LAS bf16*)(L + OFF_VT);
     LAS float* DEC = (LAS float*)(L + OFF_DEC); LAS float* CS = (LAS float*)(L + OFF_CS); LAS float* SSQ = (LAS float*)(L + OFF_SSQ);
-    LAS bf16* RQ = (LAS bf16*)(L + OFF_RQ); LAS bf16* RK = (LAS bf16*)(L + OFF_RK); LAS bf16* RV = (LAS bf16*)(L + OFF_RV); LAS bf16* RL = (LAS bf16*)(L + OFF_RL);
+    LAS bf16* RQ = (LAS bf16*)(L + OFF_RQ); LAS bf16* RK = (LAS bf16*)(L + OFF_RK); LAS bf16* RV = (LAS bf16*)(L + OFF_RV); LAS bf16* RL = (LAS bf16*)(L + OFF_RL); LAS float* ZL = (LAS float*)(L + OFF_ZL);
     const bf16* F = (const bf16*)(a.ws + WS_FEAT);
     bf16* OB = (bf16*)(a.ws + WS_OB); bf16* MG = (bf16*)(a.ws + WS_H);
     const int c = gt % DK, tg = gt / DK;
     const int vn = gt & 127, vth = gt >> 7;
-    float lbv = 0.f, abias = 0.f; float a2c[16];
-#pragma unroll
-    for (int r = 0; r < 16; ++r) a2c[r] = 0.f;
-    if (HGR) { const float* lg = a.lb_logits + dir * 1024 + head * 128 + c; lbv = 1.0f / (1.0f + __expf(lg[512] - lg[0])); }
-    else { const float* a2 = dir ? a.a2_b : a.a2_f;
-#pragma unroll
-        for (int r = 0; r < 16; ++r) a2c[r] = a2[r * 256 + head * 64 + c];
+    float abias = 0.f;
+    const int lrw = dir ? 2 : 0;
+    bf16x8 a2b[2];
+#pragma unroll
+    for (int j = 0; j < 2; ++j) a2b[j] = (bf16x8){0, 0, 0, 0, 0, 0, 0, 0};
+    if (!HGR) { const float* a2 = dir ? a.a2_b : a.a2_f;
+        if (dvq == lrw) {
+#pragma unroll
+            for (int j = 0; j < 2; ++j) { const float* ap = a2 + (8 * h) * 256 + head * 64 + 32 * j + l31; u32x4 w;
+                w.x = cvtpk(ap[0], ap[256]); w.y = cvtpk(ap[512], ap[768]); w.z = cvtpk(ap[1024], ap[1280]); w.w = cvtpk(ap[1536], ap[1792]); a2b[j] = __builtin_bit_cast(bf16x8, w); } }
         abias = (dir ? a.abias_b : a.abias_f)[head * 64 + c]; }
     const int qcol0 = HGR ? HQ + head * 128 : GQ + head * 64;
     const int kcol0 = HGR ? (dir ? HFB : HFF) + head * 128 : GK + head * 64;
@@ -456,9 +486,8 @@
     const float* gain = HGR ? a.hgrn_gain : a.gla_gain;
     const float qscale = HGR ? 0.08838834764831845f : 0.125f;
 
-    f32x4 gnv[4];
-#pragma unroll
-    for (int g4 = 0; g4 < 4; ++g4) gnv[g4] = *(const f32x4*)(gain + 32 * dvq + 8 * g4 + 4 * h);
+    LAS float* GN = (LAS float*)(L + DIRB - 512);
+    if (gt < 128) GN[gt] = gain[gt];
     f32x16 S[DK / 32];
 #pragma unroll
     for (int t = 0; t < DK / 32; ++t)
@@ -467,16 +496,21 @@
 
     constexpr int NVQ = DK / 64, VPR = DK / 8;
     u32x4 Rq[NVQ], Rk[NVQ], Rv[2], Rl = (u32x4){0u, 0u, 0u, 0u};
-#define SCAN_LOAD(s_) do { const int base_ = scan_base((s_), dir, b); \
+#define SCAN_LOAD(s_) do { const int base_ = scan_base((s_), dir, b) + ((s_) < 8 ? 1152 : b * 36); \
         _Pragma("unroll") for (int i = 0; i < NVQ; ++i) { const int vid = gt + 256 * i, ti = vid / VPR, cv = vid % VPR; const size_t row = (size_t)(base_ + (dir ? 31 - ti : ti)); \
             Rq[i] = *(const u32x4*)fptr(F, qcol0 + 8 * cv, row); Rk[i] = *(const u32x4*)fptr(F, kcol0 + 8 * cv, row); } \
         _Pragma("unroll") for (int i = 0; i < 2; ++i) { const int vid = gt + 256 * i, ti = vid >> 4, cv = vid & 15; const size_t row = (size_t)(base_ + (dir ? 31 - ti : ti)); \
             Rv[i] = *(const u32x4*)fptr(F, vcol0 + 8 * cv, row); } \
-        if (!HGR && gt < 64) { const int ti = gt >> 1; const size_t row = (size_t)(base_ + (dir ? 31 - ti : ti)); Rl = *(const u32x4*)fptr(F, lrcol + 8 * (gt & 1), row); } } while (0)
+        if (!HGR && dvq == lrw) { const int ti = lane >> 1; const size_t row = (size_t)(base_ + (dir ? 31 - ti : ti)); Rl = *(const u32x4*)fptr(F, lrcol + 8 * (lane & 1), row); } } while (0)
 #define SCAN_STORE_RAW() do { \
         _Pragma("unroll") for (int i = 0; i < NVQ; ++i) { const int vid = gt + 256 * i, ti = vid / VPR, cv = vid % VPR; *(LAS u32x4*)(RQ + ti * QS + 8 * cv) = Rq[i]; *(LAS u32x4*)(RK + ti * QS + 8 * cv) = Rk[i]; } \
         _Pragma("unroll") for (int i = 0; i < 2; ++i) { const int vid = gt + 256 * i, ti = vid >> 4, cv = vid & 15; *(LAS u32x4*)(RV + ti * VS + 8 * cv) = Rv[i]; } \
-        if (!HGR && gt < 64) *(LAS u32x4*)(RL + (gt >> 1) * 16 + 8 * (gt & 1)) = Rl; } while (0)
+        if (!HGR && dvq == lrw) { *(LAS u32x4*)(RL + (lane >> 1) * 16 + 8 * (lane & 1)) = Rl; \
+            asm volatile("s_waitcnt lgkmcnt(0)" ::: "memory"); \
+            const bf16x8 la_ = *(const LAS bf16x8*)(RL + l31 * 16 + 8 * h); \
+            _Pragma("unroll") for (int j = 0; j < 2; ++j) { f32x16 z_; _Pragma("unroll") for (int r = 0; r < 16; ++r) z_[r] = 0.f; \
+                z_ = MFMA32(la_, a2b[j], z_); \
+                _Pragma("unroll") for (int r = 0; r < 16; ++r) ZL[((r & 3) + 8 * (r >> 2) + 4 * h) * 64 + 32 * j + l31] = z_[r]; } } } while (0)
     SCAN_LOAD(0);
     SCAN_STORE_RAW();
     __syncthreads();
@@ -490,7 +524,7 @@
         if (is_out && second) {
 #pragma unroll
             for (int g4 = 0; g4 < 4; ++g4) { const int vc = 32 * dvq + 8 * g4 + 4 * h;
-                pob[g4] = *(const u32x2*)(OB + ((size_t)(mcol >> 7) * MLAT + orow) * 128 + vc); pgt[g4] = *(const u32x2*)fptr(F, gcol + vc, orow); }
+                pob[g4] = *(const u32x2*)(OB + ((size_t)(mcol >> 7) * MLAT + orow) * 128 + vc); pgt[g4] = *(const u32x2*)fptr(F, gcol + vc, orow + b * 36); }
         }
         if (s + 1 < 72) SCAN_LOAD(s + 1);
         float bl[TPT], qv[TPT], kv[TPT]; float run = HGR ? 1.f : 0.f;
@@ -499,13 +533,8 @@
             const int ti = tg * TPT + i;
             const float q = bf2f(RQ[ti * QS + c]), k = bf2f(RK[ti * QS + c]);
             if (HGR) { run *= (1.0f - k); }
-            else { float z = abias;
-                u32x4 rl[2]; rl[0] = *(const LAS u32x4*)(RL + ti * 16); rl[1] = *(const LAS u32x4*)(RL + ti * 16 + 8);
-#pragma unroll
-                for (int w = 0; w < 4; ++w) { const unsigned u0 = rl[w >> 1][(w & 1) * 2], u1 = rl[w >> 1][(w & 1) * 2 + 1];
-                    z += __builtin_bit_cast(float, u0 << 16) * a2c[4 * w] + __builtin_bit_cast(float, u0 & 0xffff0000u) * a2c[4 * w + 1]
-                       + __builtin_bit_cast(float, u1 << 16) * a2c[4 * w + 2] + __builtin_bit_cast(float, u1 & 0xffff0000u) * a2c[4 * w + 3]; }
-                run += (fminf(z, 0.f) - __logf(1.0f + __expf(-fabsf(z)))) * 0.0625f; }
+            else { const float z = abias + ZL[ti * 64 + c];
+                run += (fminf(z, 0.f) * 1.44269504089f - __builtin_amdgcn_logf(1.0f + __builtin_amdgcn_exp2f(-1.44269504089f * fabsf(z)))) * 0.0625f; }
             bl[i] = run; qv[i] = q; kv[i] = k;
         }
         CS[tg * DK + c] = run;
@@ -519,68 +548,89 @@
         float prefix = HGR ? 1.f : 0.f, btot = HGR ? 1.f : 0.f;
 #pragma unroll
         for (int t = 0; t < NG; ++t) { const float v = CS[t * DK + c]; if (HGR) { btot *= v; if (t < tg) prefix *= v; } else { btot += v; if (t < tg) prefix += v; } }
-        const float dec = HGR ? btot : __expf(btot);
-        unsigned ktp[TPT / 2];
+        const float dec = HGR ? btot : __builtin_amdgcn_exp2f(btot);
+        unsigned ktp[TPT / 2], wqp[TPT / 2], wkp[TPT / 2];
 #pragma unroll
         for (int i = 0; i < TPT; i += 2) {
-            const float e0 = HGR ? prefix * bl[i] : __expf(prefix + bl[i]), e1 = HGR ? prefix * bl[i + 1] : __expf(prefix + bl[i + 1]);
+            const float e0 = HGR ? prefix * bl[i] : __builtin_amdgcn_exp2f(prefix + bl[i]), e1 = HGR ? prefix * bl[i + 1] : __builtin_amdgcn_exp2f(prefix + bl[i + 1]);
             const float ki0 = kv[i] * __builtin_amdgcn_rcpf(e0), ki1 = kv[i + 1] * __builtin_amdgcn_rcpf(e1);
-            if (is_out) { const int ti = tg * TPT + i;
-                const unsigned wq = cvtpk(qv[i] * e0, qv[i + 1] * e1), wk = cvtpk(ki0, ki1);
-                QD[ti * QS + c] = (bf16)(wq & 0xffffu); QD[(ti + 1) * QS + c] = (bf16)(wq >> 16);
-                KI[ti * QS + c] = (bf16)(wk & 0xffffu); KI[(ti + 1) * QS + c] = (bf16)(wk >> 16); }
+            wqp[i >> 1] = cvtpk(qv[i] * e0, qv[i + 1] * e1); wkp[i >> 1] = cvtpk(ki0, ki1);
             ktp[i >> 1] = cvtpk(ki0 * dec, ki1 * dec);
+        }
+        if (is_out) {
+#pragma unroll
+            for (int i = 0; i < TPT; i += 2) { const int ti = tg * TPT + i;
+                QD[ti * QS + c] = (bf16)(wqp[i >> 1] & 0xffffu); QD[(ti + 1) * QS + c] = (bf16)(wqp[i >> 1] >> 16);
+                KI[ti * QS + c] = (bf16)(wkp[i >> 1] & 0xffffu); KI[(ti + 1) * QS + c] = (bf16)(wkp[i >> 1] >> 16); }
         }
 #pragma unroll
         for (int i = 0; i < TPT / 8; ++i) { u32x4 w; w.x = ktp[4 * i]; w.y = ktp[4 * i + 1]; w.z = ktp[4 * i + 2]; w.w = ktp[4 * i + 3]; *(LAS u32x4*)(KT + c * TS + tg * TPT + 8 * i) = w; }
         if (tg == 0) DEC[c] = dec;
         BAR_LDS();
+#define SB() __builtin_amdgcn_sched_barrier(0)
         f32x16 OT;
 #pragma unroll
         for (int r = 0; r < 16; ++r) OT[r] = 0.f;
         if (is_out) {
-            f32x16 accT;
-#pragma unroll
-            for (int r = 0; r < 16; ++r) accT[r] = 0.f;
-#pragma unroll
-            for (int s2 = 0; s2 < DK / 16; ++s2) {
-                const bf16x8 ka = *(const LAS bf16x8*)(KI + l31 * QS + 16 * s2 + 8 * h);
-                const bf16x8 qb = *(const LAS bf16x8*)(QD + l31 * QS + 16 * s2 + 8 * h);
-                accT = MFMA32(ka, qb, accT);
+            f32x16 accT0;
+#pragma unroll
+            for (int r = 0; r < 16; ++r) accT0[r] = 0.f;
+#pragma unroll
+            for (int hb = 0; hb < DK / 64; ++hb) {
+                bf16x8 kia[4], qdb[4];
+#pragma unroll
+                for (int s2 = 0; s2 < 4; ++s2) { kia[s2] = *(const LAS bf16x8*)(KI + l31 * QS + 64 * hb + 16 * s2 + 8 * h); qdb[s2] = *(const LAS bf16x8*)(QD + l31 * QS + 64 * hb + 16 * s2 + 8 * h); }
+                SB();
+#pragma unroll
+                for (int s2 = 0; s2 < 4; ++s2) accT0 = MFMA32(kia[s2], qdb[s2], accT0);
             }
-#pragma unroll
-            for (int r = 0; r < 16; ++r) { const int j = (r & 3) + 8 * (r >> 2) + 4 * h; if (j > l31) accT[r] = 0.f; }
-#pragma unroll
-            for (int u = 0; u < 2; ++u) {
-                const bf16x8 ab = pack8(accT, u);
-                const s16x4 lo = *(const LAS s16x4*)(VT + (32 * dvq + l31) * TS + 16 * u + 4 * h);
-                const s16x4 hi = *(const LAS s16x4*)(VT + (32 * dvq + l31) * TS + 16 * u + 8 + 4 * h);
-                const bf16x8 va = __builtin_shufflevector(lo, hi, 0, 1, 2, 3, 4, 5, 6, 7);
-                OT = MFMA32(va, ab, OT);
+            s16x4 vlo[2], vhi[2];
+#pragma unroll
+            for (int u = 0; u < 2; ++u) { vlo[u] = *(const LAS s16x4*)(VT + (32 * dvq + l31) * TS + 16 * u + 4 * h); vhi[u] = *(const LAS s16x4*)(VT + (32 * dvq + l31) * TS + 16 * u + 8 + 4 * h); }
+#pragma unroll
+            for (int tb = 0; tb < DK / 64; ++tb) {
+                s16x4 qlo[2][2], qhi[2][2];
+#pragma unroll
+                for (int t = 0; t < 2; ++t)
+#pragma unroll
+                    for (int u = 0; u < 2; ++u) { qlo[t][u] = *(const LAS s16x4*)(QD + l31 * QS + 64 * tb + 32 * t + 16 * u + 4 * h); qhi[t][u] = *(const LAS s16x4*)(QD + l31 * QS + 64 * tb + 32 * t + 16 * u + 8 + 4 * h); }
+                SB();
+#pragma unroll
+                for (int t = 0; t < 2; ++t) {
+                    const bf16x8 sa0 = pack8(S[2 * tb + t], 0), sa1 = pack8(S[2 * tb + t], 1);
+                    OT = MFMA32(sa0, __builtin_shufflevector(qlo[t][0], qhi[t][0], 0, 1, 2, 3, 4, 5, 6, 7), OT);
+                    OT = MFMA32(sa1, __builtin_shufflevector(qlo[t][1], qhi[t][1], 0, 1, 2, 3, 4, 5, 6, 7), OT);
+                }
             }
 #pragma unroll
-            for (int t = 0; t < DK / 32; ++t)
-#pragma unroll
-                for (int u = 0; u < 2; ++u) {
-                    const bf16x8 sa = pack8(S[t], u);
-                    const s16x4 lo = *(const LAS s16x4*)(QD + l31 * QS + 32 * t + 16 * u + 4 * h);
-                    const s16x4 hi = *(const LAS s16x4*)(QD + l31 * QS + 32 * t + 16 * u + 8 + 4 * h);
-                    const bf16x8 qb = __builtin_shufflevector(lo, hi, 0, 1, 2, 3, 4, 5, 6, 7);
-                    OT = MFMA32(sa, qb, OT);
-                }
-        }
-#pragma unroll
-        for (int t = 0; t < DK / 32; ++t) {
-#pragma unroll
-            for (int g4 = 0; g4 < 4; ++g4) { const f32x4 d4 = *(const LAS f32x4*)(DEC + 32 * t + 8 * g4 + 4 * h);
-                S[t][4 * g4] *= d4.x; S[t][4 * g4 + 1] *= d4.y; S[t][4 * g4 + 2] *= d4.z; S[t][4 * g4 + 3] *= d4.w; }
-#pragma unroll
-            for (int u = 0; u < 2; ++u) {
-                const bf16x8 ka = *(const LAS bf16x8*)(KT + (32 * t + l31) * TS + 16 * u + 8 * h);
-                const bf16x8 vb = *(const LAS bf16x8*)(VT + (32 * dvq + l31) * TS + 16 * u + 8 * h);
-                S[t] = MFMA32(ka, vb, S[t]);
+            for (int r = 0; r < 16; ++r) { const int j = (r & 3) + 8 * (r >> 2) + 4 * h; if (j > l31) accT0[r] = 0.f; }
+            OT = MFMA32(__builtin_shufflevector(vlo[0], vhi[0], 0, 1, 2, 3, 4, 5, 6, 7), pack8(accT0, 0), OT);
+            OT = MFMA32(__builtin_shufflevector(vlo[1], vhi[1], 0, 1, 2, 3, 4, 5, 6, 7), pack8(accT0, 1), OT);
+        }
+        {
+            bf16x8 vtb[2];
+#pragma unroll
+            for (int u = 0; u < 2; ++u) vtb[u] = *(const LAS bf16x8*)(VT + (32 * dvq + l31) * TS + 16 * u + 8 * h);
+#pragma unroll
+            for (int tb = 0; tb < DK / 64; ++tb) {
+                bf16x8 kta[2][2];
+#pragma unroll
+                for (int t = 0; t < 2; ++t)
+#pragma unroll
+                    for (int u = 0; u < 2; ++u) kta[t][u] = *(const LAS bf16x8*)(KT + (64 * tb + 32 * t + l31) * TS + 16 * u + 8 * h);
+#pragma unroll
+                for (int t = 0; t < 2; ++t)
+#pragma unroll
+                    for (int g4 = 0; g4 < 4; ++g4) { const f32x4 d4 = *(const LAS f32x4*)(DEC + 64 * tb + 32 * t + 8 * g4 + 4 * h); const int tt = 2 * tb + t;
+                        S[tt][4 * g4] *= d4.x; S[tt][4 * g4 + 1] *= d4.y; S[tt][4 * g4 + 2] *= d4.z; S[tt][4 * g4 + 3] *= d4.w; }
+                SB();
+#pragma unroll
+                for (int u = 0; u < 2; ++u)
+#pragma unroll
+                    for (int t = 0; t < 2; ++t) S[2 * tb + t] = MFMA32(kta[t][u], vtb[u], S[2 * tb + t]);
             }
         }
+#undef SB
         if (is_out) {
             const size_t row = orow;
             if (!second) {
@@ -602,7 +652,7 @@
                 const float rs = 1.0f / sqrtf(tot * (1.0f / 128.0f) + NORM_EPS);
 #pragma unroll
                 for (int g4 = 0; g4 < 4; ++g4) { const int vc = 32 * dvq + 8 * g4 + 4 * h;
-                    const u32x2 gw = pgt[g4]; const f32x4 gn = gnv[g4];
+                    const u32x2 gw = pgt[g4]; const f32x4 gn = *(const LAS f32x4*)(GN + vc);
                     const float y0 = OT[4 * g4] * rs * gn.x * __builtin_bit_cast(float, gw.x << 16), y1 = OT[4 * g4 + 1] * rs * gn.y * __builtin_bit_cast(float, gw.x & 0xffff0000u);
                     const float y2 = OT[4 * g4 + 2] * rs * gn.z * __builtin_bit_cast(float, gw.y << 16), y3 = OT[4 * g4 + 3] * rs * gn.w * __builtin_bit_cast(float, gw.y & 0xffff0000u);
                     u32x2 w; w.x = cvtpk(y0, y1); w.y = cvtpk(y2, y3);
@@ -610,7 +660,7 @@
             }
         }
         if (s + 1 < 72) SCAN_STORE_RAW();
-        __syncthreads();
+        if (s == 39) __syncthreads(); else BAR_LDS();
     }
 #undef SCAN_LOAD
 #undef SCAN_STORE_RAW
@@ -636,12 +686,12 @@
         pg8::EpiSwiGLU E{HID, DFF}; pg8::gemm_phase<pg8::EpiSwiGLU, pg8::StaticOrder, true, true>(lds, g, S, E); }
     SEAM(2);
     if (IN(3)) { pg8::Gemm g{HID, (const pg8::bf16_t*)(ws + WS_W1OUT), MALL, D, DFF}; pg8::StaticOrder S; S.init(MALL, D, G, cu);
-        pg8::EpiResid E{a.out, xc, mt, 2, 0.5f, DN_ALPHA}; pg8::gemm_phase<pg8::EpiResid, pg8::StaticOrder, true, true>(lds, g, S, E); }
+        pg8::EpiResid E{a.out, xc, mt, 2, 0.5f, DN_ALPHA, a.x, a.ctx, (const float*)(ws + WS_TAB), nullptr, nullptr, nullptr}; pg8::gemm_phase<pg8::EpiResid, pg8::StaticOrder, true, true>(lds, g, S, E); }
     SEAM(3);
     if (IN(4)) ln_pass<1>(a, 1, 0, MALL);
     SEAM(4);
     if (IN(5)) { pg8::Gemm g{H, (const pg8::bf16_t*)(ws + WS_WMIX), MALL, FW, D}; pg8::StaticOrder S; S.init(MALL, FW, G, cu);
-        pg8::EpiFeat E{FEAT, MALL, (const float*)(ws + WS_TAB + 256 * 1024)}; pg8::gemm_phase<pg8::EpiFeat, pg8::StaticOrder, true, true>(lds, g, S, E); }
+        pg8::EpiFeat E{FEAT, FMROWS, (const float*)(ws + WS_TAB + 256 * 1024)}; pg8::gemm_phase<pg8::EpiFeat, pg8::StaticOrder, true, true>(lds, g, S, E); }
     SEAM(5);
     if (IN(6)) {
         if (cu < 256) { const int item = cu; const int b = item >> 3, grp = (item >> 2) & 1, head = item & 3;
@@ -649,7 +699,7 @@
     }
     SEAM(6);
     if (IN(7)) { pg8::Gemm g{H, (const pg8::bf16_t*)(ws + WS_WMO), MLAT, D, D}; pg8::StaticOrder S; S.init(MLAT, D, G, cu);
-        pg8::EpiResid E{a.out, xc, mt, 5, 1.0f, DN_ALPHA}; pg8::gemm_phase<pg8::EpiResid, pg8::StaticOrder, true, true>(lds, g, S, E); }
+        pg8::EpiResid E{a.out, xc, mt, 5, 1.0f, DN_ALPHA, nullptr, nullptr, nullptr, (const float*)(ws + WS_STATS), a.ln_gain, a.ln_bias}; pg8::gemm_phase<pg8::EpiResid, pg8::StaticOrder, true, true>(lds, g, S, E); }
     SEAM(7);
     if (IN(8)) ln_pass<1>(a, 2, 1, MLAT);
     SEAM(8);
@@ -657,7 +707,7 @@
         pg8::EpiSwiGLU E{HID, DFF}; pg8::gemm_phase<pg8::EpiSwiGLU, pg8::StaticOrder, true, true>(lds, g, S, E); }
     SEAM(9);
     if (IN(10)) { pg8::Gemm g{HID, (const pg8::bf16_t*)(ws + WS_W2OUT), MLAT, D, DFF}; pg8::StaticOrder S; S.init(MLAT, D, G, cu);
-        pg8::EpiResid E{a.out, xc, mt, 8, 0.5f, DN_ALPHA}; pg8::gemm_phase<pg8::EpiResid, pg8::StaticOrder, true, true>(lds, g, S, E); }
+        pg8::EpiResid E{a.out, xc, mt, 8, 0.5f, DN_ALPHA, nullptr, nullptr, nullptr, (const float*)(ws + WS_STATS), a.ln_gain + D, a.ln_bias + D}; pg8::gemm_phase<pg8::EpiResid, pg8::StaticOrder, true, true>(lds, g, S, E); }
     SEAM(10);
     if (IN(11)) ln_pass<2>(a, 0, 2, MLAT);
 #undef IN
```
